# Kernel tuning notes

Hardware: AMD Instinct MI355X
Metric: run time of the kernel (lower is better)

## Reference

```python
"""Two layers of a chunk-causal hybrid streaming encoder, one inference step for two request groups.

Layer 0 (even): differential attention (ALiBi, chunk-causal) and forgetting attention (FoX, per-frame causal)
run as parallel head groups sharing one combined input projection and one output projection.
Layer 1 (odd): chunk-band attention (own chunk + 8 previous chunks) with a learned clipped relative-position bias.
Every layer: sandwich RMSNorm around the mixer and around a squared-ReLU MLP.

Inputs:
  x_prompt     (BATCH, SEQ, D_MODEL)        first SEQ frames of BATCH new streams (positions 0..SEQ-1)
  x_sample     (DEC_BATCH, DEC_SEQ, D_MODEL) next frames of DEC_BATCH running streams (positions PAST_LEN..)
  cache_a_k    (N_EVEN, DEC_BATCH, PAST_LEN, H_A, 2*DK_A)   differential-attention keys (both maps)
  cache_a_v    (N_EVEN, DEC_BATCH, PAST_LEN, H_A, DV_A)
  cache_b_k    (N_EVEN, DEC_BATCH, PAST_LEN, H_B, DK_B)     forgetting-attention keys
  cache_b_v    (N_EVEN, DEC_BATCH, PAST_LEN, H_B, DK_B)
  cache_b_logf (N_EVEN, DEC_BATCH, PAST_LEN, H_B)           per-row log forget values
  cache_c_k    (N_ODD, DEC_BATCH, min(512, PAST_LEN), H_C, HEAD_DIM)  chunk-band key buffer
  cache_c_v    (N_ODD, DEC_BATCH, min(512, PAST_LEN), H_C, HEAD_DIM)
  then the weights.
Output tuple:
  (y_prompt (BATCH, SEQ, D_MODEL), y_sample (DEC_BATCH, DEC_SEQ, D_MODEL),
   new_pa_k (N_EVEN, BATCH, SEQ, H_A, 2*DK_A), new_pa_v (N_EVEN, BATCH, SEQ, H_A, DV_A),
   new_pb_k, new_pb_v (N_EVEN, BATCH, SEQ, H_B, DK_B), new_pb_logf (N_EVEN, BATCH, SEQ, H_B),
   new_pc_k, new_pc_v (N_ODD, BATCH, min(512, SEQ), H_C, HEAD_DIM),
   new_sa_k (N_EVEN, DEC_BATCH, DEC_SEQ, H_A, 2*DK_A), new_sa_v (N_EVEN, DEC_BATCH, DEC_SEQ, H_A, DV_A),
   new_sb_k, new_sb_v (N_EVEN, DEC_BATCH, DEC_SEQ, H_B, DK_B), new_sb_logf (N_EVEN, DEC_BATCH, DEC_SEQ, H_B),
   new_sc_k, new_sc_v (N_ODD, DEC_BATCH, min(512, PAST_LEN), H_C, HEAD_DIM)  updated band buffers)
"""
import math
import jax, jax.numpy as jnp
from jax import lax
import numpy as np

D_MODEL = 1024
BATCH = 4
SEQ = 4096
DEPTH = 2
DEC_BATCH = 8
DEC_SEQ = 64
PAST_LEN = 1024

CHUNK = 64
Q_BLOCK = 128
N_EVEN = (DEPTH + 1) // 2
N_ODD = DEPTH // 2
HEAD_DIM = 64
H_A = 4
DK_A = HEAD_DIM
DV_A = 2 * HEAD_DIM
H_B = 8
DK_B = HEAD_DIM
H_C = D_MODEL // HEAD_DIM
C_PAST_CHUNKS = 8
C_BAND_PAST = C_PAST_CHUNKS * CHUNK
REL_CLIP = 256
D_FF = 4 * D_MODEL
NORM_EPS = 1e-6
A_QK = H_A * 2 * DK_A
A_V = H_A * DV_A
B_QK = H_B * DK_B
D_IN_EVEN = 2 * A_QK + A_V + 3 * B_QK + H_B
D_MIX = A_V + B_QK
NEG_INF = -1e30


def rmsnorm(x, g):
    xf = x.astype(jnp.float32)
    y = xf * lax.rsqrt(jnp.mean(xf * xf, axis=-1, keepdims=True) + NORM_EPS)
    return (y * g.astype(jnp.float32)).astype(x.dtype)


def alibi_slopes():
    return 2.0 ** (-8.0 * jnp.arange(1, H_A + 1, dtype=jnp.float32) / H_A)


def diff_attention(q, k, v, q_pos, k_pos, lam):
    s = jnp.einsum('bqhmd,bkhmd->bmhqk', q, k).astype(jnp.float32) * (DK_A ** -0.5)
    dist = jnp.abs(q_pos[:, None] - k_pos[None, :]).astype(jnp.float32)
    bias = -alibi_slopes()[:, None, None] * dist
    visible = (k_pos[None, :] // CHUNK) <= (q_pos[:, None] // CHUNK)
    p = jax.nn.softmax(jnp.where(visible, s + bias, NEG_INF), axis=-1)
    w = p[:, 0] - lam * p[:, 1]
    return jnp.einsum('bhqk,bkhd->bqhd', w.astype(v.dtype), v)


def forgetting_attention(q, k, v, cum_q, cum_k, q_pos, k_pos):
    s = jnp.einsum('bqhd,bkhd->bhqk', q, k).astype(jnp.float32) * (DK_B ** -0.5)
    decay = jnp.swapaxes(cum_q, 1, 2)[..., :, None] - jnp.swapaxes(cum_k, 1, 2)[..., None, :]
    visible = k_pos[None, :] <= q_pos[:, None]
    p = jax.nn.softmax(jnp.where(visible, s + decay, NEG_INF), axis=-1)
    return jnp.einsum('bhqk,bkhd->bqhd', p.astype(v.dtype), v)


def chunk_band_attention(q, k, v, q_pos, k_pos, table):
    s = jnp.einsum('bqhd,bkhd->bhqk', q, k).astype(jnp.float32) * (HEAD_DIM ** -0.5)
    rel = jnp.clip(q_pos[:, None] - k_pos[None, :], -REL_CLIP, REL_CLIP) + REL_CLIP
    bias = table.astype(jnp.float32)[:, rel]
    qc = q_pos[:, None] // CHUNK
    kc = k_pos[None, :] // CHUNK
    visible = (k_pos[None, :] >= 0) & (kc <= qc) & (kc >= qc - C_PAST_CHUNKS)
    p = jax.nn.softmax(jnp.where(visible, s + bias, NEG_INF), axis=-1)
    return jnp.einsum('bhqk,bkhd->bqhd', p.astype(v.dtype), v)


def diff_lambda(lq1, lk1, lq2, lk2, lam_init):
    f = jnp.float32
    return (jnp.exp(jnp.sum(lq1.astype(f) * lk1.astype(f)))
            - jnp.exp(jnp.sum(lq2.astype(f) * lk2.astype(f))) + lam_init)


def even_project(h, w_in, b_f):
    B, T, _ = h.shape
    z = h @ w_in
    cuts = np.cumsum([A_QK, A_QK, A_V, B_QK, B_QK, B_QK]).tolist()
    qa, ka, va, qb, kb, vb, fz = jnp.split(z, cuts, axis=-1)
    qa = qa.reshape(B, T, H_A, 2, DK_A)
    ka = ka.reshape(B, T, H_A, 2 * DK_A)
    va = va.reshape(B, T, H_A, DV_A)
    qb = qb.reshape(B, T, H_B, DK_B)
    kb = kb.reshape(B, T, H_B, DK_B)
    vb = vb.reshape(B, T, H_B, DK_B)
    logf = jax.nn.log_sigmoid(fz.astype(jnp.float32) + b_f.astype(jnp.float32))
    return qa, ka, va, qb, kb, vb, logf


def even_merge(oa, ob, subln_g, lam_init, w_out):
    B, T = oa.shape[:2]
    oa = rmsnorm(oa, subln_g) * (1.0 - lam_init)
    o = jnp.concatenate([oa.reshape(B, T, A_V), ob.reshape(B, T, B_QK)], axis=-1)
    return o @ w_out


def even_mixer_prompt(h, w_in, b_f, lam, subln_g, lam_init, w_out):
    B, T, _ = h.shape
    qa, ka, va, qb, kb, vb, logf = even_project(h, w_in, b_f)
    cum = jnp.cumsum(logf, axis=1)
    pos = jnp.arange(T, dtype=jnp.int32)
    ka5 = ka.reshape(B, T, H_A, 2, DK_A)

    def block(i):
        start = i * Q_BLOCK
        q_pos = start + jnp.arange(Q_BLOCK, dtype=jnp.int32)
        oa = diff_attention(lax.dynamic_slice_in_dim(qa, start, Q_BLOCK, axis=1), ka5, va, q_pos, pos, lam)
        ob = forgetting_attention(lax.dynamic_slice_in_dim(qb, start, Q_BLOCK, axis=1), kb, vb,
                                  lax.dynamic_slice_in_dim(cum, start, Q_BLOCK, axis=1), cum, q_pos, pos)
        return oa, ob

    oa, ob = lax.map(block, jnp.arange(T // Q_BLOCK, dtype=jnp.int32))
    oa = jnp.moveaxis(oa, 0, 1).reshape(B, T, H_A, DV_A)
    ob = jnp.moveaxis(ob, 0, 1).reshape(B, T, H_B, DK_B)
    return even_merge(oa, ob, subln_g, lam_init, w_out), (ka, va, kb, vb, logf)


def even_mixer_sample(h, c_ka, c_va, c_kb, c_vb, c_logf, w_in, b_f, lam, subln_g, lam_init, w_out):
    B, T, _ = h.shape
    P = c_ka.shape[1]
    qa, ka, va, qb, kb, vb, logf = even_project(h, w_in, b_f)
    ka_all = jnp.concatenate([c_ka, ka], axis=1).reshape(B, P + T, H_A, 2, DK_A)
    va_all = jnp.concatenate([c_va, va], axis=1)
    kb_all = jnp.concatenate([c_kb, kb], axis=1)
    vb_all = jnp.concatenate([c_vb, vb], axis=1)
    cum = jnp.cumsum(jnp.concatenate([c_logf.astype(jnp.float32), logf], axis=1), axis=1)
    q_pos = P + jnp.arange(T, dtype=jnp.int32)
    k_pos = jnp.arange(P + T, dtype=jnp.int32)
    oa = diff_attention(qa, ka_all, va_all, q_pos, k_pos, lam)
    ob = forgetting_attention(qb, kb_all, vb_all, cum[:, P:], cum, q_pos, k_pos)
    return even_merge(oa, ob, subln_g, lam_init, w_out), (ka, va, kb, vb, logf)


def odd_project(h, w_in):
    B, T, _ = h.shape
    q, k, v = jnp.split(h @ w_in, 3, axis=-1)
    return (q.reshape(B, T, H_C, HEAD_DIM), k.reshape(B, T, H_C, HEAD_DIM), v.reshape(B, T, H_C, HEAD_DIM))


def odd_mixer_prompt(h, w_in, table, w_out):
    B, T, _ = h.shape
    q, k, v = odd_project(h, w_in)
    pad = ((0, 0), (C_BAND_PAST, 0), (0, 0), (0, 0))
    kp = jnp.pad(k, pad)
    vp = jnp.pad(v, pad)
    band = C_BAND_PAST + CHUNK

    def chunk_fn(c):
        start = c * CHUNK
        q_pos = start + jnp.arange(CHUNK, dtype=jnp.int32)
        k_pos = start - C_BAND_PAST + jnp.arange(band, dtype=jnp.int32)
        return chunk_band_attention(lax.dynamic_slice_in_dim(q, start, CHUNK, axis=1),
                                    lax.dynamic_slice_in_dim(kp, start, band, axis=1),
                                    lax.dynamic_slice_in_dim(vp, start, band, axis=1),
                                    q_pos, k_pos, table)

    o = lax.map(chunk_fn, jnp.arange(T // CHUNK, dtype=jnp.int32))
    o = jnp.moveaxis(o, 0, 1).reshape(B, T, D_MODEL)
    W = min(C_BAND_PAST, T)
    return o @ w_out, (k[:, T - W:], v[:, T - W:])


def odd_mixer_sample(h, c_k, c_v, past_len, w_in, table, w_out):
    B, T, _ = h.shape
    W = c_k.shape[1]
    q, k, v = odd_project(h, w_in)
    k_all = jnp.concatenate([c_k, k], axis=1)
    v_all = jnp.concatenate([c_v, v], axis=1)
    q_pos = past_len + jnp.arange(T, dtype=jnp.int32)
    k_pos = past_len - W + jnp.arange(W + T, dtype=jnp.int32)
    o = chunk_band_attention(q, k_all, v_all, q_pos, k_pos, table).reshape(B, T, D_MODEL)
    return o @ w_out, (k_all[:, T:], v_all[:, T:])


def squared_relu_mlp(h, w_up, w_down):
    u = jax.nn.relu(h @ w_up)
    return (u * u) @ w_down


def setup_inputs(seed: int = 0) -> dict:
    key = jax.random.key(seed)
    ks = jax.random.split(key, 32)

    def nrm(k, shape, scale=1.0):
        return scale * jax.random.normal(k, shape, jnp.float32)

    w_c = min(C_BAND_PAST, PAST_LEN)
    return {
        'x_prompt': nrm(ks[0], (BATCH, SEQ, D_MODEL)),
        'x_sample': nrm(ks[1], (DEC_BATCH, DEC_SEQ, D_MODEL)),
        'cache_a_k': nrm(ks[2], (N_EVEN, DEC_BATCH, PAST_LEN, H_A, 2 * DK_A)),
        'cache_a_v': nrm(ks[3], (N_EVEN, DEC_BATCH, PAST_LEN, H_A, DV_A)),
        'cache_b_k': nrm(ks[4], (N_EVEN, DEC_BATCH, PAST_LEN, H_B, DK_B)),
        'cache_b_v': nrm(ks[5], (N_EVEN, DEC_BATCH, PAST_LEN, H_B, DK_B)),
        'cache_b_logf': jax.nn.log_sigmoid(2.0 + nrm(ks[6], (N_EVEN, DEC_BATCH, PAST_LEN, H_B), 0.5)),
        'cache_c_k': nrm(ks[7], (N_ODD, DEC_BATCH, w_c, H_C, HEAD_DIM)),
        'cache_c_v': nrm(ks[8], (N_ODD, DEC_BATCH, w_c, H_C, HEAD_DIM)),
        'w_in_even': nrm(ks[9], (N_EVEN, D_MODEL, D_IN_EVEN), D_MODEL ** -0.5),
        'b_forget': 2.0 + nrm(ks[10], (N_EVEN, H_B), 0.1),
        'lam_q1': nrm(ks[11], (N_EVEN, DK_A), 0.1),
        'lam_k1': nrm(ks[12], (N_EVEN, DK_A), 0.1),
        'lam_q2': nrm(ks[13], (N_EVEN, DK_A), 0.1),
        'lam_k2': nrm(ks[14], (N_EVEN, DK_A), 0.1),
        'subln_g': 1.0 + nrm(ks[15], (N_EVEN, DV_A), 0.05),
        'w_out_even': nrm(ks[16], (N_EVEN, D_MIX, D_MODEL), D_MIX ** -0.5),
        'w_in_odd': nrm(ks[17], (N_ODD, D_MODEL, 3 * D_MODEL), D_MODEL ** -0.5),
        'rel_bias': nrm(ks[18], (N_ODD, H_C, 2 * REL_CLIP + 1), 0.5),
        'w_out_odd': nrm(ks[19], (N_ODD, D_MODEL, D_MODEL), D_MODEL ** -0.5),
        'g_pre_mix': 1.0 + nrm(ks[20], (DEPTH, D_MODEL), 0.05),
        'g_post_mix': 1.0 + nrm(ks[21], (DEPTH, D_MODEL), 0.05),
        'g_pre_ffn': 1.0 + nrm(ks[22], (DEPTH, D_MODEL), 0.05),
        'g_post_ffn': 1.0 + nrm(ks[23], (DEPTH, D_MODEL), 0.05),
        'w_ffn_up': nrm(ks[24], (DEPTH, D_MODEL, D_FF), D_MODEL ** -0.5),
        'w_ffn_down': nrm(ks[25], (DEPTH, D_FF, D_MODEL), D_FF ** -0.5),
    }


def reference(x_prompt, x_sample, cache_a_k, cache_a_v, cache_b_k, cache_b_v, cache_b_logf,
              cache_c_k, cache_c_v, w_in_even, b_forget, lam_q1, lam_k1, lam_q2, lam_k2,
              subln_g, w_out_even, w_in_odd, rel_bias, w_out_odd, g_pre_mix, g_post_mix,
              g_pre_ffn, g_post_ffn, w_ffn_up, w_ffn_down):
    past_len = cache_b_logf.shape[2]
    xp, xs = x_prompt, x_sample
    even_p, even_s, odd_p, odd_s = [], [], [], []
    for l in range(DEPTH):
        hp = rmsnorm(xp, g_pre_mix[l])
        hs = rmsnorm(xs, g_pre_mix[l])
        if l % 2 == 0:
            e = l // 2
            lam_init = 0.8 - 0.6 * math.exp(-0.3 * l)
            lam = diff_lambda(lam_q1[e], lam_k1[e], lam_q2[e], lam_k2[e], lam_init)
            mp, rp = even_mixer_prompt(hp, w_in_even[e], b_forget[e], lam, subln_g[e], lam_init, w_out_even[e])
            ms, rs = even_mixer_sample(hs, cache_a_k[e], cache_a_v[e], cache_b_k[e], cache_b_v[e], cache_b_logf[e],
                                       w_in_even[e], b_forget[e], lam, subln_g[e], lam_init, w_out_even[e])
            even_p.append(rp)
            even_s.append(rs)
        else:
            o = l // 2
            mp, rp = odd_mixer_prompt(hp, w_in_odd[o], rel_bias[o], w_out_odd[o])
            ms, rs = odd_mixer_sample(hs, cache_c_k[o], cache_c_v[o], past_len, w_in_odd[o], rel_bias[o], w_out_odd[o])
            odd_p.append(rp)
            odd_s.append(rs)
        xp = xp + rmsnorm(mp, g_post_mix[l])
        xs = xs + rmsnorm(ms, g_post_mix[l])
        xp = xp + rmsnorm(squared_relu_mlp(rmsnorm(xp, g_pre_ffn[l]), w_ffn_up[l], w_ffn_down[l]), g_post_ffn[l])
        xs = xs + rmsnorm(squared_relu_mlp(rmsnorm(xs, g_pre_ffn[l]), w_ffn_up[l], w_ffn_down[l]), g_post_ffn[l])

    new_pa_k = jnp.stack([r[0] for r in even_p])
    new_pa_v = jnp.stack([r[1] for r in even_p])
    new_pb_k = jnp.stack([r[2] for r in even_p])
    new_pb_v = jnp.stack([r[3] for r in even_p])
    new_pb_logf = jnp.stack([r[4] for r in even_p])
    new_pc_k = jnp.stack([r[0] for r in odd_p])
    new_pc_v = jnp.stack([r[1] for r in odd_p])
    new_sa_k = jnp.stack([r[0] for r in even_s])
    new_sa_v = jnp.stack([r[1] for r in even_s])
    new_sb_k = jnp.stack([r[2] for r in even_s])
    new_sb_v = jnp.stack([r[3] for r in even_s])
    new_sb_logf = jnp.stack([r[4] for r in even_s])
    new_sc_k = jnp.stack([r[0] for r in odd_s])
    new_sc_v = jnp.stack([r[1] for r in odd_s])
    return (xp, xs, new_pa_k, new_pa_v, new_pb_k, new_pb_v, new_pb_logf, new_pc_k, new_pc_v,
            new_sa_k, new_sa_v, new_sb_k, new_sb_v, new_sb_logf, new_sc_k, new_sc_v)
```

## Files before the change

kernel.hip:

```cpp
#include <hip/hip_runtime.h>
#include <hip/hip_cooperative_groups.h>
#include <cstdio>
#include <cstdint>
namespace cg = cooperative_groups;
#ifndef MK_ONE_LAUNCH
#define MK_ONE_LAUNCH 1
#endif
namespace pg8 {
#define PG8_LAS __attribute__((address_space(3)))
typedef unsigned short bf16_t;
typedef short bf16x8 __attribute__((ext_vector_type(8)));
typedef float f32x4 __attribute__((ext_vector_type(4)));
typedef unsigned u32x4 __attribute__((ext_vector_type(4)));
constexpr int BM = 256, BK = 64, HALF = 128, HTB = HALF * BK * 2  , STAGE_BYTES = 8 * HTB, NXCD = 8, WGM = 8;

__host__ __device__ __forceinline__ int lds_byte(int r, int c) { const int st = (r >> 4) * 2 + (c >> 5), rr = r & 15, cc = c & 31, ob = rr * 64 + cc * 2; return st * 1024 + (ob ^ (((ob >> 9) & 1) << 5)); }
__host__ __device__ __forceinline__ void stage_rc(int b, int& R, int& C) { const int st = b / 1024, sb = b % 1024, swz = sb ^ (((sb >> 9) & 1) << 5); R = (st >> 1) * 16 + swz / 64; C = (st & 1) * 32 + (swz % 64) / 2; }
__host__ __device__ __forceinline__ int perm32(int rho) { const int n = rho >> 4, i = rho & 15; return 8 * (i >> 2) + 4 * n + (i & 3); }

struct Unit { int pm, pn; };
struct Gemm { const bf16_t* A; const bf16_t* Bt; int M, N, K; };

struct StaticOrder {
    int nM, nN, nwg, G, c;
    __host__ __device__ void init(int M, int N, int G_, int c_) { nM = M / BM; nN = N / BM; nwg = nM * nN; G = G_; c = c_; }
    __host__ __device__ bool next(int i, Unit& u) const {
        const long L = (long)i * G + c; if (L >= nwg) return false;
        int wgid = (int)L; { const int q = nwg / NXCD, r = nwg % NXCD, xcd = wgid % NXCD, off = wgid / NXCD; wgid = (xcd < r ? xcd * (q + 1) : r * (q + 1) + (xcd - r) * q) + off; }
        const int nig = WGM * nN, gid = wgid / nig, fm = gid * WGM, gsz = (nM - fm) < WGM ? (nM - fm) : WGM;
        u.pm = fm + ((wgid % nig) % gsz); u.pn = (wgid % nig) / gsz; return true;
    }
    __device__ __forceinline__ void a_ready(const Unit&) const {}
    __device__ __forceinline__ void done(const Unit&) const {}
};

__device__ __forceinline__ unsigned cvt_pk_bf16(float lo, float hi) { unsigned r; asm volatile("v_cvt_pk_bf16_f32 %0, %1, %2" : "=v"(r) : "v"(lo), "v"(hi)); return r; }
typedef float f32x2 __attribute__((ext_vector_type(2)));
template <class Epi, class Sched, bool ALIGN_EPI = false, bool SP2 = false>
__device__ __forceinline__ void gemm_phase(PG8_LAS unsigned char* lds, const Gemm g, const Sched& S, const Epi& E) {
    int tid_l = threadIdx.x; asm volatile("" : "+v"(tid_l));
    const int tid = tid_l, wid = __builtin_amdgcn_readfirstlane(tid >> 6), lane = tid & 63, wr = wid >> 2, wc = wid & 3, fr = lane & 15, fq = lane >> 4;
    const int K = g.K, nt = K / BK;
    unsigned voffA[2], voffB[2];
#pragma unroll
    for (int i = 0; i < 2; ++i) { int R, C; stage_rc(tid * 16 + i * 8192, R, C); const int Rb = Epi::PERM ? ((R & ~31) + perm32(R & 31)) : R;
        voffA[i] = (unsigned)(R * K + C) * 2u; voffB[i] = (unsigned)(Rb * K + C) * 2u; }
    const size_t kstep = (size_t)(BK * 2);
    const size_t hstep = (size_t)HALF * K * 2;
    const size_t tstep = 2 * hstep;
    const unsigned ldsw = (unsigned)wid * 1024u;
    const int aoff = lds_byte(wr * 64 + fr, fq * 8), boff = lds_byte(wc * 32 + fr, fq * 8);
#define PG8_SA(b, h) (((b) * 2 + (h)) * HTB)
#define PG8_SB(b, h) ((4 + (b) * 2 + (h)) * HTB)
#define PG8_STAGE(bufoff, gbase, voff) do { _Pragma("unroll") for (int _i = 0; _i < 2; ++_i) \
        __builtin_amdgcn_global_load_lds((const unsigned*)((const char*)(gbase) + (voff)[_i]), (PG8_LAS unsigned*)(lds + (bufoff) + ldsw + _i * 8192), 16, 0, 0); } while (0)
#define PG8_LDA(dst, b, h) do { _Pragma("unroll") for (int m = 0; m < 4; ++m) _Pragma("unroll") for (int k = 0; k < 2; ++k) dst[m][k] = *(const PG8_LAS bf16x8*)(lds + PG8_SA(b, h) + aoff + m * 2048 + k * 1024); } while (0)
#define PG8_LDB(dst, b, h) do { _Pragma("unroll") for (int n = 0; n < 2; ++n) _Pragma("unroll") for (int k = 0; k < 2; ++k) dst[n][k] = *(const PG8_LAS bf16x8*)(lds + PG8_SB(b, h) + boff + n * 2048 + k * 1024); } while (0)
#define PG8_MMA(ai, bj, At, Bt) do { __builtin_amdgcn_s_setprio(1); _Pragma("unroll") for (int m = 0; m < 4; ++m) _Pragma("unroll") for (int n = 0; n < 2; ++n) _Pragma("unroll") for (int k = 0; k < 2; ++k) \
        acc[ai][bj][m][n] = __builtin_amdgcn_mfma_f32_16x16x32_bf16(Bt[n][k], At[m][k], acc[ai][bj][m][n], 0, 0, 0); __builtin_amdgcn_s_setprio(0); } while (0)
#define PG8_WAIT_V(n) asm volatile("s_waitcnt vmcnt(" #n ")" ::: "memory")
#define PG8_WAIT_L(n) asm volatile("s_waitcnt lgkmcnt(" #n ")" ::: "memory")
#define PG8_BAR __builtin_amdgcn_s_barrier()
#define PG8_SCHED __builtin_amdgcn_sched_barrier(0)
    Unit cur, nxt; int ui = 0;
    if (!S.next(0, cur)) return;
    f32x4 acc[2][2][4][2];
#pragma unroll
    for (int a = 0; a < 2; ++a)
#pragma unroll
        for (int b = 0; b < 2; ++b)
#pragma unroll
            for (int m = 0; m < 4; ++m)
#pragma unroll
                for (int n = 0; n < 2; ++n) acc[a][b][m][n] = (f32x4){0.f, 0.f, 0.f, 0.f};
    bf16x8 At[4][2], B0[2][2], B1[2][2];
    const char* cA = (const char*)g.A + (size_t)cur.pm * tstep; const char* cB = (const char*)g.Bt + (size_t)cur.pn * tstep;
    S.a_ready(cur);
    if constexpr (SP2) {
        PG8_STAGE(PG8_SB(0, 0), cB, voffB); PG8_STAGE(PG8_SB(0, 1), cB + hstep, voffB); PG8_STAGE(PG8_SA(0, 0), cA, voffA); PG8_STAGE(PG8_SA(0, 1), cA + hstep, voffA);
        if (wr == 1) PG8_BAR;
        PG8_WAIT_V(2); PG8_BAR;
        PG8_STAGE(PG8_SB(1, 0), cB + kstep, voffB); PG8_STAGE(PG8_SA(1, 0), cA + kstep, voffA); PG8_STAGE(PG8_SB(1, 1), cB + hstep + kstep, voffB);
        PG8_WAIT_V(6); PG8_BAR;
    } else {
        PG8_STAGE(PG8_SB(0, 0), cB, voffB); PG8_STAGE(PG8_SA(0, 0), cA, voffA); PG8_STAGE(PG8_SB(0, 1), cB + hstep, voffB); PG8_STAGE(PG8_SA(0, 1), cA + hstep, voffA);
        if (wr == 1) PG8_BAR;
        PG8_WAIT_V(4); PG8_BAR;
        PG8_STAGE(PG8_SB(1, 0), cB + kstep, voffB); PG8_STAGE(PG8_SA(1, 0), cA + kstep, voffA); PG8_STAGE(PG8_SB(1, 1), cB + hstep + kstep, voffB);
        PG8_WAIT_V(6); PG8_BAR;
    }
    for (;;) {
        const bool has_next = S.next(ui + 1, nxt);
        const char* nA = has_next ? (const char*)g.A + (size_t)nxt.pm * tstep : cA; const char* nB = has_next ? (const char*)g.Bt + (size_t)nxt.pn * tstep : cB;
        for (int t = 0; t < nt; t += 2) {
            const bool last = (t == nt - 2);
            const char* a1 = cA + (size_t)(t + 1) * kstep;
            const char* a2 = last ? nA : cA + (size_t)(t + 2) * kstep; const char* b2 = last ? nB : cB + (size_t)(t + 2) * kstep;
            const char* a3 = a2 + kstep; const char* b3 = b2 + kstep;
            if (last && has_next) S.a_ready(nxt);
            if constexpr (SP2) {
            PG8_LDB(B0, 0, 0); PG8_LDB(B1, 0, 1); PG8_SCHED; PG8_LDA(At, 0, 0); PG8_STAGE(PG8_SA(1, 1), a1 + hstep, voffA);
            PG8_WAIT_V(8); PG8_WAIT_L(0); PG8_BAR; PG8_MMA(0, 0, At, B0); PG8_MMA(0, 1, At, B1); PG8_BAR; PG8_SCHED;
            PG8_LDA(At, 0, 1); PG8_STAGE(PG8_SB(0, 0), b2, voffB); PG8_STAGE(PG8_SB(0, 1), b2 + hstep, voffB); PG8_STAGE(PG8_SA(0, 0), a2, voffA);
            PG8_WAIT_V(8); PG8_WAIT_L(0); PG8_BAR; PG8_MMA(1, 0, At, B0); PG8_MMA(1, 1, At, B1); PG8_BAR; PG8_SCHED;
            PG8_LDB(B0, 1, 0); PG8_LDB(B1, 1, 1); PG8_SCHED; PG8_LDA(At, 1, 0); PG8_STAGE(PG8_SA(0, 1), a2 + hstep, voffA);
            PG8_WAIT_V(8); PG8_WAIT_L(0); PG8_BAR; PG8_MMA(0, 0, At, B0); PG8_MMA(0, 1, At, B1); PG8_BAR; PG8_SCHED;
            PG8_LDA(At, 1, 1); PG8_STAGE(PG8_SB(1, 0), b3, voffB); PG8_STAGE(PG8_SB(1, 1), b3 + hstep, voffB); PG8_STAGE(PG8_SA(1, 0), a3, voffA);
            PG8_WAIT_V(8); PG8_WAIT_L(0); PG8_BAR; PG8_MMA(1, 0, At, B0); PG8_MMA(1, 1, At, B1); PG8_BAR; PG8_SCHED;
            } else {
            PG8_LDB(B0, 0, 0); PG8_SCHED; PG8_LDA(At, 0, 0); PG8_STAGE(PG8_SA(1, 1), a1 + hstep, voffA);
            PG8_WAIT_L(8); PG8_BAR; PG8_WAIT_L(0); PG8_MMA(0, 0, At, B0); PG8_BAR; PG8_SCHED;
            PG8_LDB(B1, 0, 1); PG8_STAGE(PG8_SB(0, 0), b2, voffB);
            PG8_BAR; PG8_WAIT_L(0); PG8_MMA(0, 1, At, B1); PG8_BAR;
            PG8_LDA(At, 0, 1); PG8_STAGE(PG8_SA(0, 0), a2, voffA);
            PG8_BAR; PG8_WAIT_L(0); PG8_MMA(1, 0, At, B0); PG8_BAR; PG8_SCHED;
            PG8_STAGE(PG8_SB(0, 1), b2 + hstep, voffB);
            PG8_WAIT_V(6); PG8_BAR; PG8_MMA(1, 1, At, B1); PG8_BAR;
            PG8_LDB(B0, 1, 0); PG8_SCHED; PG8_LDA(At, 1, 0); PG8_STAGE(PG8_SA(0, 1), a2 + hstep, voffA);
            PG8_WAIT_L(8); PG8_BAR; PG8_WAIT_L(0); PG8_MMA(0, 0, At, B0); PG8_BAR; PG8_SCHED;
            PG8_LDB(B1, 1, 1); PG8_STAGE(PG8_SB(1, 0), b3, voffB);
            PG8_BAR; PG8_WAIT_L(0); PG8_MMA(0, 1, At, B1); PG8_BAR;
            PG8_LDA(At, 1, 1); PG8_STAGE(PG8_SA(1, 0), a3, voffA);
            PG8_BAR; PG8_WAIT_L(0); PG8_MMA(1, 0, At, B0); PG8_BAR; PG8_SCHED;
            PG8_STAGE(PG8_SB(1, 1), b3 + hstep, voffB);
            PG8_WAIT_V(6); PG8_BAR; PG8_MMA(1, 1, At, B1); PG8_BAR;
            }
        }
        if constexpr (ALIGN_EPI) { if (wr == 0) PG8_BAR; }
        if constexpr (!Epi::AFTER_DRAIN) { E(acc, cur, wr, wc, fr, fq); S.done(cur); }
        if (!has_next) break;
#pragma unroll
        for (int a = 0; a < 2; ++a)
#pragma unroll
            for (int b = 0; b < 2; ++b)
#pragma unroll
                for (int m = 0; m < 4; ++m)
#pragma unroll
                    for (int n = 0; n < 2; ++n) acc[a][b][m][n] = (f32x4){0.f, 0.f, 0.f, 0.f};
        cur = nxt; cA = nA; cB = nB; ++ui;
        if constexpr (ALIGN_EPI) { if (wr == 1) PG8_BAR; }
    }
    PG8_WAIT_V(0);
    if constexpr (!ALIGN_EPI) { if (wr == 0) PG8_BAR; }
    PG8_BAR;
    if constexpr (Epi::AFTER_DRAIN) { E.fused(acc, cur, wr, wc, fr, fq, lds, wid, lane); S.done(cur); }
#undef PG8_SA
#undef PG8_SB
#undef PG8_STAGE
#undef PG8_LDA
#undef PG8_LDB
#undef PG8_MMA
#undef PG8_WAIT_V
#undef PG8_WAIT_L
#undef PG8_BAR
#undef PG8_SCHED
}
}

typedef unsigned short bf16_t;
typedef short bf16x8 __attribute__((ext_vector_type(8)));
typedef short s16x4 __attribute__((ext_vector_type(4)));
typedef float f32x4 __attribute__((ext_vector_type(4)));
typedef float f32x2 __attribute__((ext_vector_type(2)));
typedef float f32x16 __attribute__((ext_vector_type(16)));
typedef unsigned u32x4 __attribute__((ext_vector_type(4)));
typedef unsigned u32x2 __attribute__((ext_vector_type(2)));
#define LAS __attribute__((address_space(3)))
#define DI __device__ __forceinline__

constexpr int DM = 1024, FF = 4096, MP = 16384, MS = 512, MT = MP + MS, SEQ = 4096, PAST = 1024, DSEQ = 64;
constexpr int ZP = 3072;
constexpr float LOG2E = 1.4426950408889634f;
constexpr float C2 = 0.125f * LOG2E;
constexpr float EPS = 1e-6f;
constexpr size_t O_YP = 0, O_YS = O_YP + (size_t)MP * DM, O_PAK = O_YS + (size_t)MS * DM, O_PAV = O_PAK + (size_t)MP * 512, O_PBK = O_PAV + (size_t)MP * 512,
                 O_PBV = O_PBK + (size_t)MP * 512, O_PBL = O_PBV + (size_t)MP * 512, O_PCK = O_PBL + (size_t)MP * 8, O_PCV = O_PCK + (size_t)4 * 512 * 1024,
                 O_SAK = O_PCV + (size_t)4 * 512 * 1024, O_SAV = O_SAK + (size_t)MS * 512, O_SBK = O_SAV + (size_t)MS * 512, O_SBV = O_SBK + (size_t)MS * 512,
                 O_SBL = O_SBV + (size_t)MS * 512, O_SCK = O_SBL + (size_t)MS * 8, O_SCV = O_SCK + (size_t)8 * 512 * 1024, O_END = O_SCV + (size_t)8 * 512 * 1024;
static_assert(O_END == 64622592, "output size");
constexpr size_t MiB = 1u << 20;
constexpr size_t WS_WINE = 1 * MiB, WS_WOUTE = 7 * MiB, WS_WINO = 9 * MiB, WS_WOUTO = 15 * MiB, WS_WUP = 17 * MiB  , WS_WDN = 33 * MiB  ;
constexpr size_t WS_XN = 49 * MiB, WS_Y = 82 * MiB, WS_CUMP = 115 * MiB, WS_CUMS = WS_CUMP + 524288, WS_Z = 116 * MiB, WS_ATT = 215 * MiB, WS_H = 116 * MiB, WS_END = 248 * MiB;
enum { I_XP = 0, I_XS, I_CAK, I_CAV, I_CBK, I_CBV, I_CBL, I_CCK, I_CCV, I_WINE, I_BF, I_LQ1, I_LK1, I_LQ2, I_LK2, I_SUBG, I_WOUTE, I_WINO, I_REL, I_WOUTO,
       I_GPM, I_GQM, I_GPF, I_GQF, I_WUP, I_WDN, N_IN };
constexpr int NWAVES = 8, NTHR = 512;
constexpr int LDS_BYTES = 147456;

struct Args { const float* in[N_IN]; float* out; unsigned char* ws; int ph_lo, ph_hi; };
typedef const __attribute__((address_space(4))) Args* ArgsP;
DI int launder(int v) { asm volatile("" : "+s"(v)); return v; }
DI ArgsP fresh_args() { ArgsP p = (ArgsP)__builtin_amdgcn_kernarg_segment_ptr(); asm volatile("" : "+s"(p)); return p; }

DI float wave_sum(float v) {
#pragma unroll
    for (int o = 1; o < 64; o <<= 1) v += __shfl_xor(v, o);
    return v;
}
DI unsigned pk2(float lo, float hi) { typedef __bf16 b2 __attribute__((ext_vector_type(2))); f32x2 v = {lo, hi}; b2 b = __builtin_convertvector(v, b2); return __builtin_bit_cast(unsigned, b); }
DI float bf2f(unsigned short h) { return __uint_as_float(((unsigned)h) << 16); }

template <int MODE> struct EpiX {
    static constexpr bool PERM = true, AFTER_DRAIN = false;
    bf16_t* O; int ldc; float* out;
    __device__ __forceinline__ void operator()(const pg8::f32x4 (&acc)[2][2][4][2], const pg8::Unit& u, int wr, int wc, int fr, int fq) const {
        const unsigned loff = (unsigned)(fr * ldc + 8 * fq) * 2u;
        char* ub = (char*)O + ((size_t)(u.pm * 256 + wr * 64) * ldc + u.pn * 256 + wc * 32) * 2;
        float sc = 1.f; char* fb = nullptr; unsigned floff = 0; int fpitch = 0; bool smp3 = false;
        if (MODE == 2) {
            const int seg = u.pn >> 1; fpitch = 512; floff = (unsigned)(fr * 512 + 8 * fq) * 4u;
            if (seg == 0 || seg == 3) sc = C2;
            else {
                const bool smp = u.pm >= 64;
                const size_t off = seg == 1 ? (smp ? O_SAK : O_PAK) : seg == 2 ? (smp ? O_SAV : O_PAV) : seg == 4 ? (smp ? O_SBK : O_PBK) : (smp ? O_SBV : O_PBV);
                fb = (char*)(out + off + (size_t)((smp ? u.pm - 64 : u.pm) * 256 + wr * 64) * 512 + (u.pn & 1) * 256 + wc * 32);
            }
        } else if (MODE == 3) {
            const int seg = u.pn >> 2; fpitch = 1024; floff = (unsigned)(fr * 1024 + 8 * fq) * 4u;
            if (seg == 0) sc = C2;
            else if (u.pm >= 64) { smp3 = true; fb = (char*)(out + (seg == 1 ? O_SCK : O_SCV) + (size_t)(((u.pm - 64) * 4 + wr) * 512 + 448) * 1024 + (u.pn & 3) * 256 + wc * 32); }
            else if ((u.pm & 15) >= 14) fb = (char*)(out + (seg == 1 ? O_PCK : O_PCV) + (size_t)((u.pm >> 4) * 512 + ((u.pm & 15) - 14) * 256 + wr * 64) * 1024 + (u.pn & 3) * 256 + wc * 32);
        }
#pragma unroll
        for (int ai = 0; ai < 2; ++ai)
#pragma unroll
            for (int m = 0; m < 4; ++m) {
                char* rb = ub + (size_t)(ai * 128 + m * 16) * ldc * 2;
                char* frb = nullptr;
                if (MODE >= 2 && fb) frb = fb + (size_t)((MODE == 3 && smp3) ? (ai * 1024 + m * 16) : (ai * 128 + m * 16)) * fpitch * 4;
#pragma unroll
                for (int bj = 0; bj < 2; ++bj) {
                    pg8::f32x4 v0 = acc[ai][bj][m][0], v1 = acc[ai][bj][m][1];
                    if (MODE >= 2 && frb) { *(pg8::f32x4*)(frb + bj * 512 + floff) = v0; *(pg8::f32x4*)(frb + bj * 512 + 16 + floff) = v1; }
                    if (MODE == 1) {
#pragma unroll
                        for (int e = 0; e < 4; ++e) { float a = fmaxf(v0[e], 0.f), b = fmaxf(v1[e], 0.f); v0[e] = a * a; v1[e] = b * b; }
                    }
                    if (MODE >= 2) { v0 = v0 * sc; v1 = v1 * sc; }
                    pg8::u32x4 w; w.x = pg8::cvt_pk_bf16(v0[0], v0[1]); w.y = pg8::cvt_pk_bf16(v0[2], v0[3]); w.z = pg8::cvt_pk_bf16(v1[0], v1[1]); w.w = pg8::cvt_pk_bf16(v1[2], v1[3]);
                    *(pg8::u32x4*)(rb + bj * 256 + loff) = w;
                }
                asm volatile("" ::: "memory");
            }
    }
};

namespace att {
constexpr int KP = 272, VP = 320;
constexpr int KT_B = 64 * KP, VT_B = 64 * VP;
constexpr int OFF_K = 0, OFF_V = 2 * KT_B, OFF_CUM = 2 * KT_B + 2 * VT_B  , OFF_TBL = OFF_CUM + 1024, OFF_END = OFF_TBL + 2 * 640 * 4;
static_assert(OFF_END <= 131072 && 65536 <= OFF_CUM, "attention LDS map");
struct Job {
    const bf16_t* q;
    const float* kc; const float* vc; int cpitch; int nc;
    const bf16_t* kz; const bf16_t* vz;
    int kt_lo, kt_hi, qpos0, kpos0, nq_sub;
    const float* cum; int cum_hs;
    const float* tbl;
    bf16_t* o;
    float slope2; const float* subg;
};
#define MFMA32(a, b, c) __builtin_amdgcn_mfma_f32_32x32x16_bf16((a), (b), (c), 0, 0, 0)
DI u32x4 pack8(const f32x4 a, const f32x4 b) { u32x4 r; r.x = pk2(a[0], a[1]); r.y = pk2(a[2], a[3]); r.z = pk2(b[0], b[1]); r.w = pk2(b[2], b[3]); return r; }
DI s16x4 vtr(const LAS unsigned char* p) { typedef short v4 __attribute__((ext_vector_type(4))); return __builtin_bit_cast(s16x4, __builtin_amdgcn_ds_read_tr16_b64_v4i16((LAS v4*)p)); }

DI void load_tile(const Job& J, int kt, int srow, int sch, u32x4& r0, u32x4& r1, u32x4& r2, u32x4& r3) {
    if (kt >= J.nc) {
        const size_t o0 = (size_t)((kt - J.nc) * 64 + srow) * ZP + sch * 8, o1 = o0 + (size_t)32 * ZP;
        r0 = *(const u32x4*)(J.kz + o0); r1 = *(const u32x4*)(J.kz + o1); r2 = *(const u32x4*)(J.vz + o0); r3 = *(const u32x4*)(J.vz + o1);
    }
}
DI void store_tile(const Job& J, int kt, int buf, int srow, int sch, u32x4& r0, u32x4& r1, u32x4& r2, u32x4& r3, LAS unsigned char* lds) {
    if (kt < J.nc) {
        const size_t o0 = (size_t)(kt * 64 + srow) * J.cpitch + sch * 8, o1 = o0 + (size_t)32 * J.cpitch;
        r0 = pack8(*(const f32x4*)(J.kc + o0), *(const f32x4*)(J.kc + o0 + 4)); r1 = pack8(*(const f32x4*)(J.kc + o1), *(const f32x4*)(J.kc + o1 + 4));
        r2 = pack8(*(const f32x4*)(J.vc + o0), *(const f32x4*)(J.vc + o0 + 4)); r3 = pack8(*(const f32x4*)(J.vc + o1), *(const f32x4*)(J.vc + o1 + 4));
    }
    LAS unsigned char* kb = lds + OFF_K + buf * KT_B + srow * KP + sch * 16; LAS unsigned char* vb = lds + OFF_V + buf * VT_B + srow * VP + sch * 16;
    *(LAS u32x4*)kb = r0; *(LAS u32x4*)(kb + 32 * KP) = r1; *(LAS u32x4*)vb = r2; *(LAS u32x4*)(vb + 32 * VP) = r3;
}

template <int MODE> DI Job make_job(int s_) {
    const int s = launder(s_);
    ArgsP a = fresh_args(); Job J{};
    const bf16_t* z = (const bf16_t*)(a->ws + WS_Z); bf16_t* attb = (bf16_t*)(a->ws + WS_ATT);
    if (MODE < 2) {
        const int qcol = MODE == 0 ? 0 : 1536, kcol = MODE == 0 ? 512 : 2048, vcol = MODE == 0 ? 1024 : 2560, ocol = MODE == 0 ? 0 : 512;
        if (s < 512) {
            const int j = s & 255, u = (s >> 8) ? (j >> 4) : 31 - (j >> 4), bh = j & 15, b = bh >> 2, hh = bh & 3;
            const size_t row0 = (size_t)b * SEQ + 128 * u, rb = (size_t)b * SEQ;
            J.nc = 0; J.kt_lo = 0; J.kt_hi = 2 * u + 1; J.qpos0 = 128 * u; J.kpos0 = 0; J.nq_sub = 4;
            J.q = z + row0 * ZP + qcol + hh * 128; J.kz = z + rb * ZP + kcol + hh * 128; J.vz = z + rb * ZP + vcol + hh * 128; J.o = attb + row0 * DM + ocol + hh * 128;
            J.slope2 = exp2f(-2.f * (float)(hh + 1)) * LOG2E;
            J.cum = (const float*)(a->ws + WS_CUMP) + (size_t)(b * 8 + 2 * hh) * 4096; J.cum_hs = 4096;
        } else {
            const int jj = s - 512, b = jj >> 2, hh = jj & 3; const size_t row0 = (size_t)MP + b * DSEQ;
            J.nc = 16; J.cpitch = 512; J.kt_lo = 0; J.kt_hi = 16; J.qpos0 = PAST; J.kpos0 = 0; J.nq_sub = 2;
            J.q = z + row0 * ZP + qcol + hh * 128; J.kz = z + row0 * ZP + kcol + hh * 128; J.vz = z + row0 * ZP + vcol + hh * 128; J.o = attb + row0 * DM + ocol + hh * 128;
            J.kc = a->in[MODE == 0 ? I_CAK : I_CBK] + (size_t)b * PAST * 512 + hh * 128; J.vc = a->in[MODE == 0 ? I_CAV : I_CBV] + (size_t)b * PAST * 512 + hh * 128;
            J.slope2 = exp2f(-2.f * (float)(hh + 1)) * LOG2E;
            J.cum = (const float*)(a->ws + WS_CUMS) + (size_t)(b * 8 + 2 * hh) * 1088; J.cum_hs = 1088;
        }
        J.subg = a->in[I_SUBG];
    } else {
        if (s < 1024) {
            const int bh = s & 31, b = bh >> 3, hp = bh & 7, u = s >> 5; const size_t row0 = (size_t)b * SEQ + 128 * u, rb = (size_t)b * SEQ;
            J.q = z + row0 * ZP + hp * 128; J.kz = z + rb * ZP + 1024 + hp * 128; J.vz = z + rb * ZP + 2048 + hp * 128; J.o = attb + row0 * DM + hp * 128;
            J.nc = 0; J.kt_lo = 2 * u - 8 > 0 ? 2 * u - 8 : 0; J.kt_hi = 2 * u + 1; J.qpos0 = 128 * u; J.kpos0 = 0; J.nq_sub = 4; J.tbl = a->in[I_REL] + (size_t)(2 * hp) * 513;
        } else {
            const int id = s - 1024, b = id >> 3, hp = id & 7; const size_t row0 = (size_t)MP + b * DSEQ;
            J.q = z + row0 * ZP + hp * 128; J.kz = z + row0 * ZP + 1024 + hp * 128; J.vz = z + row0 * ZP + 2048 + hp * 128; J.o = attb + row0 * DM + hp * 128;
            J.kc = a->in[I_CCK] + (size_t)b * 512 * 1024 + hp * 128; J.vc = a->in[I_CCV] + (size_t)b * 512 * 1024 + hp * 128; J.cpitch = 1024; J.nc = 8;
            J.kt_lo = 0; J.kt_hi = 8; J.qpos0 = PAST; J.kpos0 = 512; J.nq_sub = 2; J.tbl = a->in[I_REL] + (size_t)(2 * hp) * 513;
        }
    }
    return J;
}

template <int MODE>
DI void attn_unit(LAS unsigned char* lds, const int slot) {
    constexpr int NDB = (MODE == 0) ? 4 : 2;
    int tid_l = threadIdx.x; asm volatile("" : "+v"(tid_l));
    const int tid = tid_l, lane = tid & 63, wid = __builtin_amdgcn_readfirstlane(tid >> 6);
    const int qs = wid >> 1, half = wid & 1, r32 = lane & 31, hi = lane >> 5;
    const int srow = tid >> 4, sch = tid & 15;
    const int qin = (32 * qs + r32) & 63;
    bool active; int qc_w, kc0, kt, nt, qk0;
    bf16x8 qr[4];
    u32x4 r0 = {0u, 0u, 0u, 0u}, r1 = r0, r2 = r0, r3 = r0; float cumv = 0.f;
    __syncthreads();
    {
        const Job J = make_job<MODE>(slot);
        active = qs < J.nq_sub; qc_w = (J.qpos0 + 32 * qs) >> 6; kc0 = J.kpos0 >> 6; kt = J.kt_lo; nt = J.kt_hi - J.kt_lo + 1; qk0 = J.qpos0 - J.kpos0;
        if (MODE == 2) {
            for (int e = tid; e < 1280; e += NTHR) { const int hs = e >= 640 ? 1 : 0, idx = e - hs * 640, rel = idx - 63, c = (rel > 256 ? 256 : rel) + 256;
                ((LAS float*)(lds + OFF_TBL))[e] = J.tbl[hs * 513 + c] * LOG2E; }
        }
        const bf16_t* qp = J.q + (size_t)((active ? 32 * qs : 0) + r32) * ZP + half * 64 + 8 * hi;
#pragma unroll
        for (int d0 = 0; d0 < 4; ++d0) qr[d0] = *(const bf16x8*)(qp + 16 * d0);
        load_tile(J, kt, srow, sch, r0, r1, r2, r3);
        if (MODE == 1 && tid < 128) cumv = J.cum[(size_t)(tid >> 6) * J.cum_hs + kt * 64 + (tid & 63)];
        store_tile(J, kt, 0, srow, sch, r0, r1, r2, r3, lds);
        if (MODE == 1 && tid < 128) ((LAS float*)(lds + OFF_CUM))[tid] = cumv;
    }
    f32x16 o[NDB];
#pragma unroll
    for (int d = 0; d < NDB; ++d)
#pragma unroll
        for (int i = 0; i < 16; ++i) o[d][i] = 0.f;
    float m_run = -INFINITY, l_run = 0.f;
    __syncthreads();
    const int b16 = (lane >> 4) & 1, q4 = (lane & 15) >> 2, p4 = lane & 3;
    const int vcol0 = (MODE == 0) ? 0 : 64 * half;
    for (int it = 0; it < nt; ++it, ++kt) {
        const int buf = it & 1; const bool more = it + 1 < nt;
        float slope2 = 0.f;
        {
            const Job J = make_job<MODE>(slot);
            if (more) { load_tile(J, kt + 1, srow, sch, r0, r1, r2, r3); if (MODE == 1 && tid < 128) cumv = J.cum[(size_t)(tid >> 6) * J.cum_hs + (kt + 1) * 64 + (tid & 63)]; }
            if (MODE == 0) slope2 = J.slope2;
        }
        const int kc = kc0 + kt;
        const bool vis = active && kc <= qc_w && (MODE != 2 || kc >= qc_w - 8);
        if (vis) {
            const LAS unsigned char* Kb = lds + OFF_K + buf * KT_B + r32 * KP + half * 128 + hi * 16;
            f32x16 p0, p1;
#pragma unroll
            for (int i = 0; i < 16; ++i) { p0[i] = 0.f; p1[i] = 0.f; }
#pragma unroll
            for (int d0 = 0; d0 < 4; ++d0) {
                const bf16x8 kf0 = *(const LAS bf16x8*)(Kb + d0 * 32), kf1 = *(const LAS bf16x8*)(Kb + 32 * KP + d0 * 32);
                p0 = MFMA32(kf0, qr[d0], p0); p1 = MFMA32(kf1, qr[d0], p1);
            }
            const int qk = qk0 + 32 * qs + r32 - kt * 64 - 4 * hi;
            if (MODE == 0) {
                const float qrel = (float)qk;
#pragma unroll
                for (int i = 0; i < 16; ++i) { const float ci = (float)((i & 3) + 8 * (i >> 2));
                    p0[i] = fmaf(-slope2, fabsf(qrel - ci), p0[i]); p1[i] = fmaf(-slope2, fabsf(qrel - 32.f - ci), p1[i]); }
            } else if (MODE == 1) {
                const LAS float* ct = (const LAS float*)(lds + OFF_CUM) + buf * 128 + half * 64 + 4 * hi;
#pragma unroll
                for (int g = 0; g < 4; ++g) { const f32x4 c0 = *(const LAS f32x4*)(ct + 8 * g), c1 = *(const LAS f32x4*)(ct + 32 + 8 * g);
#pragma unroll
                    for (int e = 0; e < 4; ++e) { p0[4 * g + e] -= c0[e]; p1[4 * g + e] -= c1[e]; } }
                if (kc == qc_w) {
#pragma unroll
                    for (int i = 0; i < 16; ++i) { const int kin = (i & 3) + 8 * (i >> 2) + 4 * hi; if (kin > qin) p0[i] = -INFINITY; if (kin + 32 > qin) p1[i] = -INFINITY; }
                }
            } else {
                const LAS float* tb = (const LAS float*)(lds + OFF_TBL) + half * 640 + (qk + 63 - 59);
#pragma unroll
                for (int i = 0; i < 16; ++i) { const int ci = (i & 3) + 8 * (i >> 2); p0[i] += tb[59 - ci]; p1[i] += tb[59 - 32 - ci]; }
            }
            float mx = fmaxf(p0[0], p1[0]);
#pragma unroll
            for (int i = 1; i < 16; ++i) mx = fmaxf(mx, fmaxf(p0[i], p1[i]));
            mx = fmaxf(mx, __shfl_xor(mx, 32));
            const float m_new = fmaxf(m_run, mx), alpha = __builtin_amdgcn_exp2f(m_run - m_new);
            m_run = m_new; l_run *= alpha;
#pragma unroll
            for (int d = 0; d < NDB; ++d)
#pragma unroll
                for (int i = 0; i < 16; ++i) o[d][i] *= alpha;
            float ls = 0.f;
#pragma unroll
            for (int i = 0; i < 16; ++i) { p0[i] = __builtin_amdgcn_exp2f(p0[i] - m_new); p1[i] = __builtin_amdgcn_exp2f(p1[i] - m_new); ls += p0[i] + p1[i]; }
            l_run += ls;
            bf16x8 pf[4];
            { u32x4 t;
              t.x = pk2(p0[0], p0[1]); t.y = pk2(p0[2], p0[3]); t.z = pk2(p0[4], p0[5]); t.w = pk2(p0[6], p0[7]); pf[0] = __builtin_bit_cast(bf16x8, t);
              t.x = pk2(p0[8], p0[9]); t.y = pk2(p0[10], p0[11]); t.z = pk2(p0[12], p0[13]); t.w = pk2(p0[14], p0[15]); pf[1] = __builtin_bit_cast(bf16x8, t);
              t.x = pk2(p1[0], p1[1]); t.y = pk2(p1[2], p1[3]); t.z = pk2(p1[4], p1[5]); t.w = pk2(p1[6], p1[7]); pf[2] = __builtin_bit_cast(bf16x8, t);
              t.x = pk2(p1[8], p1[9]); t.y = pk2(p1[10], p1[11]); t.z = pk2(p1[12], p1[13]); t.w = pk2(p1[14], p1[15]); pf[3] = __builtin_bit_cast(bf16x8, t); }
            const LAS unsigned char* Vb = lds + OFF_V + buf * VT_B + (4 * hi + q4) * VP + (vcol0 + 16 * b16 + 4 * p4) * 2;
#pragma unroll
            for (int ks = 0; ks < 4; ++ks) {
#pragma unroll
                for (int d = 0; d < NDB; ++d) {
                    const LAS unsigned char* a = Vb + (16 * ks) * VP + d * 64;
                    const s16x4 lo = vtr(a), hv = vtr(a + 8 * VP);
                    const bf16x8 vf = __builtin_shufflevector(lo, hv, 0, 1, 2, 3, 4, 5, 6, 7);
                    o[d] = MFMA32(vf, pf[ks], o[d]);
                }
                __builtin_amdgcn_sched_barrier(0);
            }
        }
        if (more) {
            const Job J = make_job<MODE>(slot);
            store_tile(J, kt + 1, buf ^ 1, srow, sch, r0, r1, r2, r3, lds); if (MODE == 1 && tid < 128) ((LAS float*)(lds + OFF_CUM))[(buf ^ 1) * 128 + tid] = cumv;
        }
        __syncthreads();
    }
    const float l_tot = l_run + __shfl_xor(l_run, 32);
    const float inv = active ? 1.f / l_tot : 0.f;
    if (MODE != 0) {
        if (active) {
            const Job J = make_job<MODE>(slot);
            bf16_t* op = J.o + (size_t)(32 * qs + r32) * DM + half * 64 + 4 * hi;
#pragma unroll
            for (int d = 0; d < NDB; ++d)
#pragma unroll
                for (int g = 0; g < 4; ++g) { u32x2 w; w.x = pk2(o[d][4 * g] * inv, o[d][4 * g + 1] * inv); w.y = pk2(o[d][4 * g + 2] * inv, o[d][4 * g + 3] * inv);
                    *(u32x2*)(op + 32 * d + 8 * g) = w; }
        }
    } else {
        LAS float* ex = (LAS float*)lds + qs * 4096 + lane;
        if (active && half == 1) {
#pragma unroll
            for (int d = 0; d < NDB; ++d)
#pragma unroll
                for (int i = 0; i < 16; ++i) ex[(d * 16 + i) * 64] = o[d][i] * inv;
        }
        __syncthreads();
        if (active && half == 0) {
            const Job J = make_job<MODE>(slot);
            ArgsP a = fresh_args();
            const float lam = expf(wave_sum(a->in[I_LQ1][lane] * a->in[I_LK1][lane])) - expf(wave_sum(a->in[I_LQ2][lane] * a->in[I_LK2][lane])) + 0.2f;
            float ss = 0.f;
#pragma unroll
            for (int d = 0; d < NDB; ++d)
#pragma unroll
                for (int i = 0; i < 16; ++i) { const float v = o[d][i] * inv - lam * ex[(d * 16 + i) * 64]; o[d][i] = v; ss += v * v; }
            ss += __shfl_xor(ss, 32);
            const float rs = rsqrtf(ss * (1.f / 128.f) + EPS) * 0.8f;
            bf16_t* op = J.o + (size_t)(32 * qs + r32) * DM + 4 * hi;
#pragma unroll
            for (int d = 0; d < NDB; ++d)
#pragma unroll
                for (int g = 0; g < 4; ++g) { const f32x4 gg = *(const f32x4*)(J.subg + 32 * d + 8 * g + 4 * hi);
                    u32x2 w; w.x = pk2(o[d][4 * g] * rs * gg[0], o[d][4 * g + 1] * rs * gg[1]); w.y = pk2(o[d][4 * g + 2] * rs * gg[2], o[d][4 * g + 3] * rs * gg[3]);
                    *(u32x2*)(op + 32 * d + 8 * g) = w; }
        }
    }
}
}

#define LDS_WAIT() asm volatile("s_waitcnt lgkmcnt(0)" ::: "memory")
DI void transpose_item(const float* W, int ldw, int K, int nblk, bf16_t* WT, LAS float* scr, int item, int lane) {
    const int kb = item / nblk, nb = item - kb * nblk, k0 = 64 * kb, n0 = 32 * nb;
#pragma unroll 8
    for (int i = 0; i < 32; ++i) { const int kk = 2 * i + (lane >> 5); scr[kk * 33 + (lane & 31)] = W[(size_t)(k0 + kk) * ldw + n0 + (lane & 31)]; }
    LDS_WAIT();
    const int c = lane & 7;
#pragma unroll
    for (int j = 0; j < 4; ++j) { const int n = (lane >> 3) + 8 * j; const LAS float* s = scr + (8 * c) * 33 + n;
        u32x4 o; o.x = pk2(s[0 * 33], s[1 * 33]); o.y = pk2(s[2 * 33], s[3 * 33]); o.z = pk2(s[4 * 33], s[5 * 33]); o.w = pk2(s[6 * 33], s[7 * 33]);
        *(u32x4*)(WT + (size_t)(n0 + n) * K + k0 + 8 * c) = o; }
    LDS_WAIT();
}
DI float log_sigmoid(float x) { return fminf(x, 0.f) - log1pf(expf(-fabsf(x))); }

DI void prologue_phase(LAS unsigned char* lds, ArgsP a, int tid, int lane, int wave) {
    unsigned char* ws = a->ws;
    const int gw = launder((int)blockIdx.x) * NWAVES + wave, NGW = launder((int)gridDim.x) * NWAVES;
    {
        LAS float* scr = (LAS float*)(lds + wave * 8448);
        constexpr int I_IN = 16 * 96, I_O = 16 * 32, I_UP = 16 * 128, I_DN = 64 * 32;
        constexpr int NITEMS = 2 * I_IN + 2 * I_O + 2 * I_UP + 2 * I_DN;
        for (int it = gw; it < NITEMS; it += NGW) {
            int r = it;
            if (r < I_IN) { transpose_item(a->in[I_WINE], 3080, 1024, 96, (bf16_t*)(ws + WS_WINE), scr, r, lane); continue; } r -= I_IN;
            if (r < I_IN) { transpose_item(a->in[I_WINO], 3072, 1024, 96, (bf16_t*)(ws + WS_WINO), scr, r, lane); continue; } r -= I_IN;
            if (r < I_O) { transpose_item(a->in[I_WOUTE], 1024, 1024, 32, (bf16_t*)(ws + WS_WOUTE), scr, r, lane); continue; } r -= I_O;
            if (r < I_O) { transpose_item(a->in[I_WOUTO], 1024, 1024, 32, (bf16_t*)(ws + WS_WOUTO), scr, r, lane); continue; } r -= I_O;
            if (r < 2 * I_UP) { const int l = r / I_UP; transpose_item(a->in[I_WUP] + (size_t)l * 1024 * 4096, 4096, 1024, 128, (bf16_t*)(ws + WS_WUP + l * 8 * MiB), scr, r - l * I_UP, lane); continue; } r -= 2 * I_UP;
            { const int l = r / I_DN; transpose_item(a->in[I_WDN] + (size_t)l * 4096 * 1024, 1024, 4096, 32, (bf16_t*)(ws + WS_WDN + l * 8 * MiB), scr, r - l * I_DN, lane); }
        }
    }
    {
        const size_t per_b = (size_t)448 * 1024 / 4, total = 2 * 8 * per_b;
        for (size_t i = (size_t)blockIdx.x * NTHR + tid; i < total; i += (size_t)gridDim.x * NTHR) {
            const int kv = (int)(i / (8 * per_b)); const size_t r = i - (size_t)kv * 8 * per_b; const int b = (int)(r / per_b); const size_t e = r - (size_t)b * per_b;
            const f32x4* src = (const f32x4*)(a->in[kv ? I_CCV : I_CCK] + (size_t)b * 512 * 1024 + 64 * 1024) + e;
            f32x4* dst = (f32x4*)(a->out + (kv ? O_SCV : O_SCK) + (size_t)b * 512 * 1024) + e;
            *dst = *src;
        }
    }
    LAS float* wf = (LAS float*)(lds + 98304);
    __syncthreads();
    for (int e = tid; e < 8192; e += NTHR) { const int k = e >> 3, o = e & 7; wf[o * 1024 + k] = a->in[I_WINE][(size_t)k * 3080 + 3072 + o]; }
    __syncthreads();
    const float* gp = a->in[I_GPM]; bf16_t* xn = (bf16_t*)(ws + WS_XN);
    f32x4 g[4];
#pragma unroll
    for (int j = 0; j < 4; ++j) g[j] = ((const f32x4*)gp)[lane + 64 * j];
    for (int m = gw; m < MT; m += NGW) {
        const float* xr = m < MP ? a->in[I_XP] + (size_t)m * DM : a->in[I_XS] + (size_t)(m - MP) * DM;
        f32x4 v[4]; float ss = 0.f;
#pragma unroll
        for (int j = 0; j < 4; ++j) { v[j] = ((const f32x4*)xr)[lane + 64 * j]; ss += (v[j].x * v[j].x + v[j].y * v[j].y) + (v[j].z * v[j].z + v[j].w * v[j].w); }
#pragma unroll
        for (int j = 0; j < 4; ++j) ((f32x4*)(a->out + (size_t)m * DM))[lane + 64 * j] = v[j];
        const float rstd = rsqrtf(wave_sum(ss) * (1.f / DM) + EPS);
#pragma unroll
        for (int j = 0; j < 4; ++j) { v[j] = v[j] * rstd * g[j]; u32x2 w; w.x = pk2(v[j].x, v[j].y); w.y = pk2(v[j].z, v[j].w); ((u32x2*)(xn + (size_t)m * DM))[lane + 64 * j] = w; }
        float mine = 0.f;
#pragma unroll
        for (int o = 0; o < 8; ++o) { float acc = 0.f;
#pragma unroll
            for (int j = 0; j < 4; ++j) { const f32x4 w = *(const LAS f32x4*)(wf + o * 1024 + 4 * (lane + 64 * j)); acc += (v[j].x * w.x + v[j].y * w.y) + (v[j].z * w.z + v[j].w * w.w); }
            acc = wave_sum(acc); if (lane == o) mine = acc; }
        if (lane < 8) { const float lf = log_sigmoid(mine + a->in[I_BF][lane]);
            if (m < MP) a->out[O_PBL + (size_t)m * 8 + lane] = lf; else a->out[O_SBL + (size_t)(m - MP) * 8 + lane] = lf; }
    }
}

DI void scan_seq(ArgsP a, int seq, int lane) {
    float* cump = (float*)(a->ws + WS_CUMP); float* cums = (float*)(a->ws + WS_CUMS);
    const bool smp = seq >= 32; const int s = smp ? seq - 32 : seq, b = s >> 3, h = s & 7, n = smp ? 17 : 64, i0 = lane * n;
    const float* src0 = smp ? a->in[I_CBL] + (size_t)b * 1024 * 8 + h : a->out + O_PBL + (size_t)b * 4096 * 8 + h;
    const float* src1 = a->out + O_SBL + (size_t)b * 64 * 8 + h;
    float* dst = smp ? cums + (size_t)(b * 8 + h) * 1088 : cump + (size_t)(b * 8 + h) * 4096;
    float tot = 0.f;
    for (int i = 0; i < n; ++i) { const int idx = i0 + i; tot += (smp && idx >= 1024) ? src1[(size_t)(idx - 1024) * 8] : src0[(size_t)idx * 8]; }
    float x = tot;
#pragma unroll
    for (int o = 1; o < 64; o <<= 1) { const float t = __shfl_up(x, o); if (lane >= o) x += t; }
    float run = x - tot;
    for (int i = 0; i < n; ++i) { const int idx = i0 + i; run += (smp && idx >= 1024) ? src1[(size_t)(idx - 1024) * 8] : src0[(size_t)idx * 8]; dst[idx] = run * LOG2E; }
}

DI void rows_phase(ArgsP a, const float* gpost, const float* gnext, int lane, int wave) {
    const bf16_t* Y = (const bf16_t*)(a->ws + WS_Y); bf16_t* xn = (bf16_t*)(a->ws + WS_XN);
    const int gw = launder((int)blockIdx.x) * NWAVES + wave, NGW = launder((int)gridDim.x) * NWAVES;
    for (int m = gw; m < MT; m += NGW) {
        f32x4 y[4], x[4]; float ss = 0.f;
#pragma unroll
        for (int j = 0; j < 4; ++j) { const u32x2 w = ((const u32x2*)(Y + (size_t)m * DM))[lane + 64 * j];
            y[j].x = __uint_as_float(w.x << 16); y[j].y = __uint_as_float(w.x & 0xffff0000u); y[j].z = __uint_as_float(w.y << 16); y[j].w = __uint_as_float(w.y & 0xffff0000u);
            ss += (y[j].x * y[j].x + y[j].y * y[j].y) + (y[j].z * y[j].z + y[j].w * y[j].w);
            x[j] = ((const f32x4*)(a->out + (size_t)m * DM))[lane + 64 * j]; }
        const float rstd = rsqrtf(wave_sum(ss) * (1.f / DM) + EPS);
        float s2 = 0.f;
#pragma unroll
        for (int j = 0; j < 4; ++j) { const f32x4 g = ((const f32x4*)gpost)[lane + 64 * j]; x[j] = x[j] + y[j] * rstd * g;
            ((f32x4*)(a->out + (size_t)m * DM))[lane + 64 * j] = x[j]; s2 += (x[j].x * x[j].x + x[j].y * x[j].y) + (x[j].z * x[j].z + x[j].w * x[j].w); }
        if (gnext) {
            const float r2 = rsqrtf(wave_sum(s2) * (1.f / DM) + EPS);
#pragma unroll
            for (int j = 0; j < 4; ++j) { const f32x4 g = ((const f32x4*)gnext)[lane + 64 * j]; const f32x4 h = x[j] * r2 * g;
                u32x2 w; w.x = pk2(h.x, h.y); w.y = pk2(h.z, h.w); ((u32x2*)(xn + (size_t)m * DM))[lane + 64 * j] = w; }
        }
    }
}

DI void attn_even_phase(LAS unsigned char* lds) {
    const int bx = launder((int)blockIdx.x), G = launder((int)gridDim.x);
#ifndef T_NO_M0
    for (int s = bx; s < 544; s += G) att::attn_unit<0>(lds, s);
#endif
    for (int i = 0;; ++i) {
        int s = i * G + bx;
        if (G == 256 && i == 2) s = (bx >= 32 && bx < 64) ? 512 + bx - 32 : 544;
        if (s >= 544) break;
#ifndef T_NO_M1
        att::attn_unit<1>(lds, s);
#endif
    }
}
DI void attn_odd_phase(LAS unsigned char* lds) {
    const int bx = launder((int)blockIdx.x), G = launder((int)gridDim.x);
    for (int s = bx; s < 1088; s += G) att::attn_unit<2>(lds, s);
}

typedef unsigned short bf16;
#define XB_TMO      128
#define XB_XCNT(j)  (256  + 64 * (j))
#define XB_XSUB(j)  (1280 + 64 * (j))
#define XB_XGEN(j)  (2304 + 64 * (j))
#define XB_TOP      3328
#define XB_TOPGEN   3392
#define XCD_BAR_WORDS 3456
#define XB_SPIN_CAP (1u << 18)

__device__ __forceinline__ unsigned xb_ld(unsigned* p)              { return __hip_atomic_load(p, __ATOMIC_RELAXED, __HIP_MEMORY_SCOPE_AGENT); }
__device__ __forceinline__ unsigned xb_add(unsigned* p, unsigned v) { return __hip_atomic_fetch_add(p, v, __ATOMIC_RELAXED, __HIP_MEMORY_SCOPE_AGENT); }
__device__ __forceinline__ unsigned xb_xcc_id() { return (unsigned)__builtin_amdgcn_s_getreg((3 << 11) | 20) & 0xFu; }
#define XB_SPIN(cond, bar) do { unsigned _sp = 0; while (cond) { __builtin_amdgcn_s_sleep(1); \
    if ((++_sp & 255u) == 0u) { if (xb_ld(&(bar)[XB_TMO])) break; if (_sp > XB_SPIN_CAP) { atomicAdd(&(bar)[XB_TMO], 1u); break; } } } } while (0)

struct XcdBarrier {
    unsigned* bar; unsigned x;
    volatile LAS unsigned* st;
};

__device__ __forceinline__ XcdBarrier xcd_barrier_post(unsigned* bar, volatile LAS unsigned* st) {
    XcdBarrier b; b.bar = bar; b.x = xb_xcc_id(); b.st = st;
    if (threadIdx.x == 0) (void)xb_add(&bar[XB_XCNT(b.x)], 1u);
    return b;
}
__device__ __forceinline__ void xcd_barrier_complete(unsigned* bar, unsigned x, unsigned& nloc, unsigned& nx) {
    const unsigned G = gridDim.x * gridDim.y * gridDim.z;
    unsigned sum, cnt, mine, sp = 0u;
    for (;;) {
        sum = 0u; cnt = 0u; mine = 0u;
#pragma unroll
        for (unsigned j = 0; j < 16; ++j) { const unsigned c = xb_ld(&bar[XB_XCNT(j)]); sum += c; cnt += (c > 0u) ? 1u : 0u; mine = (j == x) ? c : mine; }
        if (sum == G) break;
        __builtin_amdgcn_s_sleep(1);
        if ((++sp & 255u) == 0u) { if (xb_ld(&bar[XB_TMO])) break; if (sp > XB_SPIN_CAP) { atomicAdd(&bar[XB_TMO], 1u); break; } }
    }
    nloc = mine > 0u ? mine : 1u; nx = cnt > 0u ? cnt : 1u;
}

__device__ __forceinline__ void xcd_barrier(const XcdBarrier& b) {
    asm volatile("s_waitcnt vmcnt(0)" ::: "memory");
    __syncthreads();
    if (threadIdx.x == 0) {
        unsigned* bar = b.bar;
        __builtin_amdgcn_s_waitcnt(0);
        unsigned nloc = b.st[0], nx = b.st[1];
        if (nloc == 0u) { xcd_barrier_complete(bar, b.x, nloc, nx); b.st[0] = nloc; b.st[1] = nx; }
        const unsigned old = xb_add(&bar[XB_XSUB(b.x)], 1u);
        const unsigned gen = old / nloc;
        if (old + 1u == (gen + 1u) * nloc) {
            __builtin_amdgcn_fence(__ATOMIC_RELEASE, "agent");
            asm volatile("s_waitcnt vmcnt(0)" ::: "memory");
            const unsigned og = xb_add(&bar[XB_TOP], 1u);
            const unsigned tg = og / nx;
            if (og + 1u == (tg + 1u) * nx) xb_add(&bar[XB_TOPGEN], 1u);
            else XB_SPIN(xb_ld(&bar[XB_TOPGEN]) == tg, bar);
            __builtin_amdgcn_fence(__ATOMIC_ACQUIRE, "agent");
            xb_add(&bar[XB_XGEN(b.x)], 1u);
            asm volatile("s_waitcnt vmcnt(0)" ::: "memory");
        } else {
            XB_SPIN(xb_ld(&bar[XB_XGEN(b.x)]) == gen, bar);
            __builtin_amdgcn_fence(__ATOMIC_ACQUIRE, "agent");
            asm volatile("s_waitcnt vmcnt(0)" ::: "memory");
        }
    }
    __syncthreads();
}

template <int PH_LO, int PH_HI>
__global__ void __launch_bounds__(NTHR, 2) fwd_kernel(Args a_unused) {
    extern __shared__ __attribute__((aligned(16))) unsigned char lds_raw[];
    LAS unsigned char* lds = (LAS unsigned char*)lds_raw;
    cg::grid_group grid = cg::this_grid();
    constexpr bool ONE = (PH_HI - PH_LO) > 1;
    if (ONE) {
        { int t0 = threadIdx.x; if (t0 < 64) ((LAS unsigned*)(lds + 131072))[t0] = 0u; }
        __syncthreads();
        ArgsP a0 = fresh_args();
        (void)xcd_barrier_post((unsigned*)a0->ws, (volatile LAS unsigned*)(lds + 131072 + 32));
    }
#define IN(k) (PH_LO <= (k) && (k) < PH_HI)
#define SEAM(k) do { if (IN(k) && IN((k) + 1)) { if ((k) == PH_LO) grid.sync(); else { ArgsP ab = fresh_args(); XcdBarrier bb; bb.bar = (unsigned*)ab->ws; bb.x = xb_xcc_id(); bb.st = (volatile LAS unsigned*)(lds + 131072 + 32); xcd_barrier(bb); } } } while (0)
#define PHASE_ARGS int tid = threadIdx.x; asm volatile("" : "+v"(tid)); const int lane = tid & 63, wave = __builtin_amdgcn_readfirstlane(tid >> 6); (void)lane; (void)wave; ArgsP a = fresh_args(); unsigned char* ws = a->ws; (void)ws; const int bx_ = launder((int)blockIdx.x), G_ = launder((int)gridDim.x); (void)bx_; (void)G_
    if (IN(0)) { PHASE_ARGS; prologue_phase(lds, a, tid, lane, wave); __syncthreads(); }
    SEAM(0);
#pragma unroll
    for (int l = 0; l < 2; ++l) {
        const int p = l * 7;
        if (IN(p + 1)) {
            PHASE_ARGS;
            if (l == 0) {
                if (bx_ >= 64 && bx_ < 76) scan_seq(a, (bx_ - 64) * 8 + wave, lane);
                else if (G_ < 76 && bx_ == 0) { for (int q = wave; q < 96; q += NWAVES) scan_seq(a, q, lane); }
                __syncthreads();
                pg8::Gemm g{(const bf16_t*)(ws + WS_XN), (const bf16_t*)(ws + WS_WINE), MT, 3072, DM}; pg8::StaticOrder S; S.init(MT, 3072, G_, bx_);
                EpiX<2> E{(bf16_t*)(ws + WS_Z), ZP, a->out};
                pg8::gemm_phase<EpiX<2>, pg8::StaticOrder, true, true>(lds, g, S, E);
            } else {
                pg8::Gemm g{(const bf16_t*)(ws + WS_XN), (const bf16_t*)(ws + WS_WINO), MT, 3072, DM}; pg8::StaticOrder S; S.init(MT, 3072, G_, bx_);
                EpiX<3> E{(bf16_t*)(ws + WS_Z), ZP, a->out};
                pg8::gemm_phase<EpiX<3>, pg8::StaticOrder, true, true>(lds, g, S, E);
            }
        }
        SEAM(p + 1);
        if (IN(p + 2)) {
#ifndef T_NO_EVEN
            if (l == 0) attn_even_phase(lds);
#endif
#ifndef T_NO_ODD
            if (l == 1) attn_odd_phase(lds);
#endif
            __syncthreads(); }
        SEAM(p + 2);
        if (IN(p + 3)) {
            PHASE_ARGS;
            pg8::Gemm g{(const bf16_t*)(ws + WS_ATT), (const bf16_t*)(ws + (l == 0 ? WS_WOUTE : WS_WOUTO)), MT, DM, DM}; pg8::StaticOrder S; S.init(MT, DM, G_, bx_);
            EpiX<0> E{(bf16_t*)(ws + WS_Y), DM, nullptr};
            pg8::gemm_phase<EpiX<0>, pg8::StaticOrder, true, true>(lds, g, S, E);
        }
        SEAM(p + 3);
        if (IN(p + 4)) { PHASE_ARGS; rows_phase(a, a->in[I_GQM] + l * DM, a->in[I_GPF] + l * DM, lane, wave); }
        SEAM(p + 4);
        if (IN(p + 5)) {
            PHASE_ARGS;
            pg8::Gemm g{(const bf16_t*)(ws + WS_XN), (const bf16_t*)(ws + WS_WUP + l * 8 * MiB), MT, FF, DM}; pg8::StaticOrder S; S.init(MT, FF, G_, bx_);
            EpiX<1> E{(bf16_t*)(ws + WS_H), FF, nullptr};
            pg8::gemm_phase<EpiX<1>, pg8::StaticOrder, true, true>(lds, g, S, E);
        }
        SEAM(p + 5);
        if (IN(p + 6)) {
            PHASE_ARGS;
            pg8::Gemm g{(const bf16_t*)(ws + WS_H), (const bf16_t*)(ws + WS_WDN + l * 8 * MiB), MT, DM, FF}; pg8::StaticOrder S; S.init(MT, DM, G_, bx_);
            EpiX<0> E{(bf16_t*)(ws + WS_Y), DM, nullptr};
            pg8::gemm_phase<EpiX<0>, pg8::StaticOrder, true, true>(lds, g, S, E);
        }
        SEAM(p + 6);
        if (IN(p + 7)) { PHASE_ARGS; rows_phase(a, a->in[I_GQF] + l * DM, l == 0 ? a->in[I_GPM] + DM : nullptr, lane, wave); }
        SEAM(p + 7);
    }
#undef IN
#undef SEAM
}

#if MK_ONE_LAUNCH
#define KFN (fwd_kernel<0, 15>)
#else
#define KFN (fwd_kernel<0, 1>)
typedef void (*kfn_t)(Args);
static kfn_t kfns[15] = {fwd_kernel<0, 1>, fwd_kernel<1, 2>, fwd_kernel<2, 3>, fwd_kernel<3, 4>, fwd_kernel<4, 5>, fwd_kernel<5, 6>, fwd_kernel<6, 7>, fwd_kernel<7, 8>,
                         fwd_kernel<8, 9>, fwd_kernel<9, 10>, fwd_kernel<10, 11>, fwd_kernel<11, 12>, fwd_kernel<12, 13>, fwd_kernel<13, 14>, fwd_kernel<14, 15>};
#endif
extern "C" void kernel_launch(void* const* d_in, const int* in_sizes, int n_in, void* d_out, int out_size, void* d_ws, size_t ws_size, hipStream_t stream) {
    static int grid = 0;
    if (grid == 0) {
        if (n_in != N_IN || (size_t)out_size != O_END || ws_size < WS_END) { fprintf(stderr, "kernel_launch: unexpected shapes (n_in %d out %d ws %zu)\n", n_in, out_size, ws_size); grid = -1; return; }
        int dev = 0, cus = 0, per_cu = 0;
        (void)hipGetDevice(&dev); (void)hipDeviceGetAttribute(&cus, hipDeviceAttributeMultiprocessorCount, dev);
        if (hipFuncSetAttribute((const void*)KFN, hipFuncAttributeMaxDynamicSharedMemorySize, LDS_BYTES) != hipSuccess) { fprintf(stderr, "kernel_launch: hipFuncSetAttribute failed\n"); grid = -1; return; }
#if !MK_ONE_LAUNCH
        for (int k = 1; k < 15; ++k) (void)hipFuncSetAttribute((const void*)kfns[k], hipFuncAttributeMaxDynamicSharedMemorySize, LDS_BYTES);
#endif
        (void)hipOccupancyMaxActiveBlocksPerMultiprocessor(&per_cu, (const void*)KFN, NTHR, LDS_BYTES);
        if (per_cu < 1) per_cu = 1;
        (void)hipGetLastError();
        grid = cus * per_cu;
        fprintf(stderr, "kernel_launch: grid %d (cus %d x %d)\n", grid, cus, per_cu);
    }
    if (grid < 0) return;
    Args a{};
    for (int i = 0; i < N_IN; ++i) a.in[i] = (const float*)d_in[i];
    a.out = (float*)d_out; a.ws = (unsigned char*)d_ws;
#if MK_ONE_LAUNCH
    if (hipMemsetAsync(d_ws, 0, 16384, stream) != hipSuccess) { fprintf(stderr, "kernel_launch: memset failed\n"); return; }
    a.ph_lo = 0; a.ph_hi = 15;
    void* args[] = {&a};
    hipError_t e = hipLaunchCooperativeKernel((const void*)KFN, dim3(grid), dim3(NTHR), args, LDS_BYTES, stream);
    if (e != hipSuccess) fprintf(stderr, "cooperative launch failed: %s (grid %d)\n", hipGetErrorString(e), grid);
#else
    for (int k = 0; k < 15; ++k) { a.ph_lo = k; a.ph_hi = k + 1; hipLaunchKernelGGL(kfns[k], dim3(grid), dim3(NTHR), LDS_BYTES, stream, a); }
#endif
}
```

Measured before the change: 1.757 ms.

## Unroll attention loop with deeper prefetch, lazy softmax rescale, split-K sample GEMMs

The attention inner loop is unrolled by two and K/V tiles are prefetched two steps ahead using a second register set. Bias terms are now written straight into the MFMA accumulators, and the online-softmax rescale is skipped unless the running max grows past a threshold. The small sample-row slices of the out-projection and FFN-down GEMMs move to a separate split-K MFMA routine whose partial sums are reduced in the row-norm phase, so the big GEMMs cover only the prompt rows. The workspace weight layout is rearranged and a phase-duplication timing macro is added, which raises register pressure, code size and numerical-range risk from the lazy rescale.

Result: faster. 1.680 ms (-4.4%).

```diff
diff --git a/kernel.hip b/kernel.hip
--- a/kernel.hip
+++ b/kernel.hip
@@ -179,7 +179,9 @@
                  O_SBL = O_SBV + (size_t)MS * 512, O_SCK = O_SBL + (size_t)MS * 8, O_SCV = O_SCK + (size_t)8 * 512 * 1024, O_END = O_SCV + (size_t)8 * 512 * 1024;
 static_assert(O_END == 64622592, "output size");
 constexpr size_t MiB = 1u << 20;
-constexpr size_t WS_WINE = 1 * MiB, WS_WOUTE = 7 * MiB, WS_WINO = 9 * MiB, WS_WOUTO = 15 * MiB, WS_WUP = 17 * MiB  , WS_WDN = 33 * MiB  ;
+constexpr size_t WS_WINE = 1 * MiB, WS_WOUTE = 7 * MiB, WS_WUP0 = 9 * MiB, WS_WDN0 = 17 * MiB, WS_WINO = 25 * MiB, WS_WOUTO = 31 * MiB, WS_WUP1 = 33 * MiB, WS_WDN1 = 41 * MiB;
+constexpr size_t WS_PART_DN = 1 * MiB;
+constexpr size_t WS_PART_OUT = 116 * MiB;
 constexpr size_t WS_XN = 49 * MiB, WS_Y = 82 * MiB, WS_CUMP = 115 * MiB, WS_CUMS = WS_CUMP + 524288, WS_Z = 116 * MiB, WS_ATT = 215 * MiB, WS_H = 116 * MiB, WS_END = 248 * MiB;
 enum { I_XP = 0, I_XS, I_CAK, I_CAV, I_CBK, I_CBV, I_CBL, I_CCK, I_CCV, I_WINE, I_BF, I_LQ1, I_LK1, I_LQ2, I_LK2, I_SUBG, I_WOUTE, I_WINO, I_REL, I_WOUTO,
        I_GPM, I_GQM, I_GPF, I_GQF, I_WUP, I_WDN, N_IN };
@@ -326,10 +328,11 @@
     const int qin = (32 * qs + r32) & 63;
     bool active; int qc_w, kc0, kt, nt, qk0;
     bf16x8 qr[4];
-    u32x4 r0 = {0u, 0u, 0u, 0u}, r1 = r0, r2 = r0, r3 = r0; float cumv = 0.f;
+    u32x4 r0 = {0u, 0u, 0u, 0u}, r1 = r0, r2 = r0, r3 = r0, n0 = r0, n1 = r0, n2 = r0, n3 = r0; float cumv = 0.f, cumn = 0.f;
     __syncthreads();
+    Job J = make_job<MODE>(slot);
+    const float slope2 = J.slope2;
     {
-        const Job J = make_job<MODE>(slot);
         active = qs < J.nq_sub; qc_w = (J.qpos0 + 32 * qs) >> 6; kc0 = J.kpos0 >> 6; kt = J.kt_lo; nt = J.kt_hi - J.kt_lo + 1; qk0 = J.qpos0 - J.kpos0;
         if (MODE == 2) {
             for (int e = tid; e < 1280; e += NTHR) { const int hs = e >= 640 ? 1 : 0, idx = e - hs * 640, rel = idx - 63, c = (rel > 256 ? 256 : rel) + 256;
@@ -342,70 +345,85 @@
         if (MODE == 1 && tid < 128) cumv = J.cum[(size_t)(tid >> 6) * J.cum_hs + kt * 64 + (tid & 63)];
         store_tile(J, kt, 0, srow, sch, r0, r1, r2, r3, lds);
         if (MODE == 1 && tid < 128) ((LAS float*)(lds + OFF_CUM))[tid] = cumv;
+        if (nt > 1) { load_tile(J, kt + 1, srow, sch, r0, r1, r2, r3); if (MODE == 1 && tid < 128) cumv = J.cum[(size_t)(tid >> 6) * J.cum_hs + (kt + 1) * 64 + (tid & 63)]; }
     }
     f32x16 o[NDB];
 #pragma unroll
     for (int d = 0; d < NDB; ++d)
 #pragma unroll
         for (int i = 0; i < 16; ++i) o[d][i] = 0.f;
-    float m_run = -INFINITY, l_run = 0.f;
+    float m_ref = 0.f, l_run = 0.f; bool first = true;
     __syncthreads();
     const int b16 = (lane >> 4) & 1, q4 = (lane & 15) >> 2, p4 = lane & 3;
     const int vcol0 = (MODE == 0) ? 0 : 64 * half;
-    for (int it = 0; it < nt; ++it, ++kt) {
+    for (int it = 0; it < nt; ++kt) {
+        {
         const int buf = it & 1; const bool more = it + 1 < nt;
-        float slope2 = 0.f;
         {
-            const Job J = make_job<MODE>(slot);
-            if (more) { load_tile(J, kt + 1, srow, sch, r0, r1, r2, r3); if (MODE == 1 && tid < 128) cumv = J.cum[(size_t)(tid >> 6) * J.cum_hs + (kt + 1) * 64 + (tid & 63)]; }
-            if (MODE == 0) slope2 = J.slope2;
+            if (it + 2 < nt) { load_tile(J, kt + 2, srow, sch, n0, n1, n2, n3); if (MODE == 1 && tid < 128) cumn = J.cum[(size_t)(tid >> 6) * J.cum_hs + (kt + 2) * 64 + (tid & 63)]; }
         }
         const int kc = kc0 + kt;
         const bool vis = active && kc <= qc_w && (MODE != 2 || kc >= qc_w - 8);
         if (vis) {
             const LAS unsigned char* Kb = lds + OFF_K + buf * KT_B + r32 * KP + half * 128 + hi * 16;
+            const int qk = qk0 + 32 * qs + r32 - kt * 64 - 4 * hi;
+            bf16x8 kf[8];
+#pragma unroll
+            for (int d0 = 0; d0 < 4; ++d0) { kf[2 * d0] = *(const LAS bf16x8*)(Kb + d0 * 32); kf[2 * d0 + 1] = *(const LAS bf16x8*)(Kb + 32 * KP + d0 * 32); }
             f32x16 p0, p1;
-#pragma unroll
-            for (int i = 0; i < 16; ++i) { p0[i] = 0.f; p1[i] = 0.f; }
-#pragma unroll
-            for (int d0 = 0; d0 < 4; ++d0) {
-                const bf16x8 kf0 = *(const LAS bf16x8*)(Kb + d0 * 32), kf1 = *(const LAS bf16x8*)(Kb + 32 * KP + d0 * 32);
-                p0 = MFMA32(kf0, qr[d0], p0); p1 = MFMA32(kf1, qr[d0], p1);
-            }
-            const int qk = qk0 + 32 * qs + r32 - kt * 64 - 4 * hi;
             if (MODE == 0) {
-                const float qrel = (float)qk;
-#pragma unroll
-                for (int i = 0; i < 16; ++i) { const float ci = (float)((i & 3) + 8 * (i >> 2));
-                    p0[i] = fmaf(-slope2, fabsf(qrel - ci), p0[i]); p1[i] = fmaf(-slope2, fabsf(qrel - 32.f - ci), p1[i]); }
+                if (kc < qc_w) {
+                    const float base = fmaf(-slope2, (float)qk, -m_ref);
+#pragma unroll
+                    for (int i = 0; i < 16; ++i) { const float ci = (float)((i & 3) + 8 * (i >> 2)); p0[i] = fmaf(slope2, ci, base); p1[i] = fmaf(slope2, ci + 32.f, base); }
+                } else {
+                    const float qrel = (float)qk, nm = -m_ref;
+#pragma unroll
+                    for (int i = 0; i < 16; ++i) { const float ci = (float)((i & 3) + 8 * (i >> 2)); p0[i] = fmaf(-slope2, fabsf(qrel - ci), nm); p1[i] = fmaf(-slope2, fabsf(qrel - 32.f - ci), nm); }
+                }
             } else if (MODE == 1) {
-                const LAS float* ct = (const LAS float*)(lds + OFF_CUM) + buf * 128 + half * 64 + 4 * hi;
+                const LAS float* ct = (const LAS float*)(lds + OFF_CUM) + buf * 128 + half * 64 + 4 * hi; const float nm = -m_ref;
 #pragma unroll
                 for (int g = 0; g < 4; ++g) { const f32x4 c0 = *(const LAS f32x4*)(ct + 8 * g), c1 = *(const LAS f32x4*)(ct + 32 + 8 * g);
 #pragma unroll
-                    for (int e = 0; e < 4; ++e) { p0[4 * g + e] -= c0[e]; p1[4 * g + e] -= c1[e]; } }
-                if (kc == qc_w) {
-#pragma unroll
-                    for (int i = 0; i < 16; ++i) { const int kin = (i & 3) + 8 * (i >> 2) + 4 * hi; if (kin > qin) p0[i] = -INFINITY; if (kin + 32 > qin) p1[i] = -INFINITY; }
-                }
+                    for (int e = 0; e < 4; ++e) { p0[4 * g + e] = nm - c0[e]; p1[4 * g + e] = nm - c1[e]; } }
             } else {
                 const LAS float* tb = (const LAS float*)(lds + OFF_TBL) + half * 640 + (qk + 63 - 59);
 #pragma unroll
-                for (int i = 0; i < 16; ++i) { const int ci = (i & 3) + 8 * (i >> 2); p0[i] += tb[59 - ci]; p1[i] += tb[59 - 32 - ci]; }
-            }
-            float mx = fmaxf(p0[0], p1[0]);
-#pragma unroll
-            for (int i = 1; i < 16; ++i) mx = fmaxf(mx, fmaxf(p0[i], p1[i]));
-            mx = fmaxf(mx, __shfl_xor(mx, 32));
-            const float m_new = fmaxf(m_run, mx), alpha = __builtin_amdgcn_exp2f(m_run - m_new);
-            m_run = m_new; l_run *= alpha;
-#pragma unroll
-            for (int d = 0; d < NDB; ++d)
-#pragma unroll
-                for (int i = 0; i < 16; ++i) o[d][i] *= alpha;
+                for (int i = 0; i < 16; ++i) { const int ci = (i & 3) + 8 * (i >> 2); p0[i] = tb[59 - ci] - m_ref; p1[i] = tb[59 - 32 - ci] - m_ref; }
+            }
+            __builtin_amdgcn_sched_barrier(0);
+#pragma unroll
+            for (int d0 = 0; d0 < 4; ++d0) { p0 = MFMA32(kf[2 * d0], qr[d0], p0); p1 = MFMA32(kf[2 * d0 + 1], qr[d0], p1); }
+            const LAS unsigned char* Vb = lds + OFF_V + buf * VT_B + (4 * hi + q4) * VP + (vcol0 + 16 * b16 + 4 * p4) * 2;
+            s16x4 vr[2][NDB][2];
+#pragma unroll
+            for (int d = 0; d < NDB; ++d) { vr[0][d][0] = vtr(Vb + d * 64); vr[0][d][1] = vtr(Vb + d * 64 + 8 * VP); }
+            __builtin_amdgcn_sched_barrier(0);
+            if (MODE == 1 && kc == qc_w) {
+#pragma unroll
+                for (int i = 0; i < 16; ++i) { const int kin = (i & 3) + 8 * (i >> 2) + 4 * hi; if (kin > qin) p0[i] = -INFINITY; if (kin + 32 > qin) p1[i] = -INFINITY; }
+            }
+            float mx = fmaxf(fmaxf(p0[0], p1[0]), p0[1]);
+#pragma unroll
+            for (int i = 2; i < 16; i += 2) mx = fmaxf(fmaxf(mx, p0[i]), p0[i + 1]);
+#pragma unroll
+            for (int i = 1; i < 16; i += 2) mx = fmaxf(fmaxf(mx, p1[i]), p1[i + 1 < 16 ? i + 1 : i]);
+            { auto rr = __builtin_amdgcn_permlane32_swap(__float_as_uint(mx), __float_as_uint(mx), false, false); mx = fmaxf(__uint_as_float(rr[0]), __uint_as_float(rr[1])); }
+            if (first || __any(mx > 8.f)) {
+                const float dl = first ? mx : fmaxf(mx, 0.f), f = first ? 1.f : __builtin_amdgcn_exp2f(-dl);
+                m_ref += dl; l_run *= f;
+#pragma unroll
+                for (int i = 0; i < 16; ++i) { p0[i] -= dl; p1[i] -= dl; }
+#pragma unroll
+                for (int d = 0; d < NDB; ++d)
+#pragma unroll
+                    for (int i = 0; i < 16; ++i) o[d][i] *= f;
+                first = false;
+            }
             float ls = 0.f;
 #pragma unroll
-            for (int i = 0; i < 16; ++i) { p0[i] = __builtin_amdgcn_exp2f(p0[i] - m_new); p1[i] = __builtin_amdgcn_exp2f(p1[i] - m_new); ls += p0[i] + p1[i]; }
+            for (int i = 0; i < 16; ++i) { p0[i] = __builtin_amdgcn_exp2f(p0[i]); p1[i] = __builtin_amdgcn_exp2f(p1[i]); ls += p0[i] + p1[i]; }
             l_run += ls;
             bf16x8 pf[4];
             { u32x4 t;
@@ -413,24 +431,123 @@
               t.x = pk2(p0[8], p0[9]); t.y = pk2(p0[10], p0[11]); t.z = pk2(p0[12], p0[13]); t.w = pk2(p0[14], p0[15]); pf[1] = __builtin_bit_cast(bf16x8, t);
               t.x = pk2(p1[0], p1[1]); t.y = pk2(p1[2], p1[3]); t.z = pk2(p1[4], p1[5]); t.w = pk2(p1[6], p1[7]); pf[2] = __builtin_bit_cast(bf16x8, t);
               t.x = pk2(p1[8], p1[9]); t.y = pk2(p1[10], p1[11]); t.z = pk2(p1[12], p1[13]); t.w = pk2(p1[14], p1[15]); pf[3] = __builtin_bit_cast(bf16x8, t); }
-            const LAS unsigned char* Vb = lds + OFF_V + buf * VT_B + (4 * hi + q4) * VP + (vcol0 + 16 * b16 + 4 * p4) * 2;
 #pragma unroll
             for (int ks = 0; ks < 4; ++ks) {
+                if (ks < 3) {
+#pragma unroll
+                    for (int d = 0; d < NDB; ++d) { const LAS unsigned char* a = Vb + (16 * (ks + 1)) * VP + d * 64; vr[(ks + 1) & 1][d][0] = vtr(a); vr[(ks + 1) & 1][d][1] = vtr(a + 8 * VP); }
+                }
+                __builtin_amdgcn_sched_barrier(0);
 #pragma unroll
                 for (int d = 0; d < NDB; ++d) {
-                    const LAS unsigned char* a = Vb + (16 * ks) * VP + d * 64;
-                    const s16x4 lo = vtr(a), hv = vtr(a + 8 * VP);
-                    const bf16x8 vf = __builtin_shufflevector(lo, hv, 0, 1, 2, 3, 4, 5, 6, 7);
+                    const bf16x8 vf = __builtin_shufflevector(vr[ks & 1][d][0], vr[ks & 1][d][1], 0, 1, 2, 3, 4, 5, 6, 7);
                     o[d] = MFMA32(vf, pf[ks], o[d]);
                 }
                 __builtin_amdgcn_sched_barrier(0);
             }
         }
         if (more) {
-            const Job J = make_job<MODE>(slot);
             store_tile(J, kt + 1, buf ^ 1, srow, sch, r0, r1, r2, r3, lds); if (MODE == 1 && tid < 128) ((LAS float*)(lds + OFF_CUM))[(buf ^ 1) * 128 + tid] = cumv;
         }
         __syncthreads();
+        }
+        ++it; ++kt;
+        if (it >= nt) break;
+        {
+        const int buf = it & 1; const bool more = it + 1 < nt;
+        {
+            if (it + 2 < nt) { load_tile(J, kt + 2, srow, sch, r0, r1, r2, r3); if (MODE == 1 && tid < 128) cumv = J.cum[(size_t)(tid >> 6) * J.cum_hs + (kt + 2) * 64 + (tid & 63)]; }
+        }
+        const int kc = kc0 + kt;
+        const bool vis = active && kc <= qc_w && (MODE != 2 || kc >= qc_w - 8);
+        if (vis) {
+            const LAS unsigned char* Kb = lds + OFF_K + buf * KT_B + r32 * KP + half * 128 + hi * 16;
+            const int qk = qk0 + 32 * qs + r32 - kt * 64 - 4 * hi;
+            bf16x8 kf[8];
+#pragma unroll
+            for (int d0 = 0; d0 < 4; ++d0) { kf[2 * d0] = *(const LAS bf16x8*)(Kb + d0 * 32); kf[2 * d0 + 1] = *(const LAS bf16x8*)(Kb + 32 * KP + d0 * 32); }
+            f32x16 p0, p1;
+            if (MODE == 0) {
+                if (kc < qc_w) {
+                    const float base = fmaf(-slope2, (float)qk, -m_ref);
+#pragma unroll
+                    for (int i = 0; i < 16; ++i) { const float ci = (float)((i & 3) + 8 * (i >> 2)); p0[i] = fmaf(slope2, ci, base); p1[i] = fmaf(slope2, ci + 32.f, base); }
+                } else {
+                    const float qrel = (float)qk, nm = -m_ref;
+#pragma unroll
+                    for (int i = 0; i < 16; ++i) { const float ci = (float)((i & 3) + 8 * (i >> 2)); p0[i] = fmaf(-slope2, fabsf(qrel - ci), nm); p1[i] = fmaf(-slope2, fabsf(qrel - 32.f - ci), nm); }
+                }
+            } else if (MODE == 1) {
+                const LAS float* ct = (const LAS float*)(lds + OFF_CUM) + buf * 128 + half * 64 + 4 * hi; const float nm = -m_ref;
+#pragma unroll
+                for (int g = 0; g < 4; ++g) { const f32x4 c0 = *(const LAS f32x4*)(ct + 8 * g), c1 = *(const LAS f32x4*)(ct + 32 + 8 * g);
+#pragma unroll
+                    for (int e = 0; e < 4; ++e) { p0[4 * g + e] = nm - c0[e]; p1[4 * g + e] = nm - c1[e]; } }
+            } else {
+                const LAS float* tb = (const LAS float*)(lds + OFF_TBL) + half * 640 + (qk + 63 - 59);
+#pragma unroll
+                for (int i = 0; i < 16; ++i) { const int ci = (i & 3) + 8 * (i >> 2); p0[i] = tb[59 - ci] - m_ref; p1[i] = tb[59 - 32 - ci] - m_ref; }
+            }
+            __builtin_amdgcn_sched_barrier(0);
+#pragma unroll
+            for (int d0 = 0; d0 < 4; ++d0) { p0 = MFMA32(kf[2 * d0], qr[d0], p0); p1 = MFMA32(kf[2 * d0 + 1], qr[d0], p1); }
+            const LAS unsigned char* Vb = lds + OFF_V + buf * VT_B + (4 * hi + q4) * VP + (vcol0 + 16 * b16 + 4 * p4) * 2;
+            s16x4 vr[2][NDB][2];
+#pragma unroll
+            for (int d = 0; d < NDB; ++d) { vr[0][d][0] = vtr(Vb + d * 64); vr[0][d][1] = vtr(Vb + d * 64 + 8 * VP); }
+            __builtin_amdgcn_sched_barrier(0);
+            if (MODE == 1 && kc == qc_w) {
+#pragma unroll
+                for (int i = 0; i < 16; ++i) { const int kin = (i & 3) + 8 * (i >> 2) + 4 * hi; if (kin > qin) p0[i] = -INFINITY; if (kin + 32 > qin) p1[i] = -INFINITY; }
+            }
+            float mx = fmaxf(fmaxf(p0[0], p1[0]), p0[1]);
+#pragma unroll
+            for (int i = 2; i < 16; i += 2) mx = fmaxf(fmaxf(mx, p0[i]), p0[i + 1]);
+#pragma unroll
+            for (int i = 1; i < 16; i += 2) mx = fmaxf(fmaxf(mx, p1[i]), p1[i + 1 < 16 ? i + 1 : i]);
+            { auto rr = __builtin_amdgcn_permlane32_swap(__float_as_uint(mx), __float_as_uint(mx), false, false); mx = fmaxf(__uint_as_float(rr[0]), __uint_as_float(rr[1])); }
+            if (first || __any(mx > 8.f)) {
+                const float dl = first ? mx : fmaxf(mx, 0.f), f = first ? 1.f : __builtin_amdgcn_exp2f(-dl);
+                m_ref += dl; l_run *= f;
+#pragma unroll
+                for (int i = 0; i < 16; ++i) { p0[i] -= dl; p1[i] -= dl; }
+#pragma unroll
+                for (int d = 0; d < NDB; ++d)
+#pragma unroll
+                    for (int i = 0; i < 16; ++i) o[d][i] *= f;
+                first = false;
+            }
+            float ls = 0.f;
+#pragma unroll
+            for (int i = 0; i < 16; ++i) { p0[i] = __builtin_amdgcn_exp2f(p0[i]); p1[i] = __builtin_amdgcn_exp2f(p1[i]); ls += p0[i] + p1[i]; }
+            l_run += ls;
+            bf16x8 pf[4];
+            { u32x4 t;
+              t.x = pk2(p0[0], p0[1]); t.y = pk2(p0[2], p0[3]); t.z = pk2(p0[4], p0[5]); t.w = pk2(p0[6], p0[7]); pf[0] = __builtin_bit_cast(bf16x8, t);
+              t.x = pk2(p0[8], p0[9]); t.y = pk2(p0[10], p0[11]); t.z = pk2(p0[12], p0[13]); t.w = pk2(p0[14], p0[15]); pf[1] = __builtin_bit_cast(bf16x8, t);
+              t.x = pk2(p1[0], p1[1]); t.y = pk2(p1[2], p1[3]); t.z = pk2(p1[4], p1[5]); t.w = pk2(p1[6], p1[7]); pf[2] = __builtin_bit_cast(bf16x8, t);
+              t.x = pk2(p1[8], p1[9]); t.y = pk2(p1[10], p1[11]); t.z = pk2(p1[12], p1[13]); t.w = pk2(p1[14], p1[15]); pf[3] = __builtin_bit_cast(bf16x8, t); }
+#pragma unroll
+            for (int ks = 0; ks < 4; ++ks) {
+                if (ks < 3) {
+#pragma unroll
+                    for (int d = 0; d < NDB; ++d) { const LAS unsigned char* a = Vb + (16 * (ks + 1)) * VP + d * 64; vr[(ks + 1) & 1][d][0] = vtr(a); vr[(ks + 1) & 1][d][1] = vtr(a + 8 * VP); }
+                }
+                __builtin_amdgcn_sched_barrier(0);
+#pragma unroll
+                for (int d = 0; d < NDB; ++d) {
+                    const bf16x8 vf = __builtin_shufflevector(vr[ks & 1][d][0], vr[ks & 1][d][1], 0, 1, 2, 3, 4, 5, 6, 7);
+                    o[d] = MFMA32(vf, pf[ks], o[d]);
+                }
+                __builtin_amdgcn_sched_barrier(0);
+            }
+        }
+        if (more) {
+            store_tile(J, kt + 1, buf ^ 1, srow, sch, n0, n1, n2, n3, lds); if (MODE == 1 && tid < 128) ((LAS float*)(lds + OFF_CUM))[(buf ^ 1) * 128 + tid] = cumn;
+        }
+        __syncthreads();
+        }
+        ++it;
     }
     const float l_tot = l_run + __shfl_xor(l_run, 32);
     const float inv = active ? 1.f / l_tot : 0.f;
@@ -504,8 +621,8 @@
             if (r < I_IN) { transpose_item(a->in[I_WINO], 3072, 1024, 96, (bf16_t*)(ws + WS_WINO), scr, r, lane); continue; } r -= I_IN;
             if (r < I_O) { transpose_item(a->in[I_WOUTE], 1024, 1024, 32, (bf16_t*)(ws + WS_WOUTE), scr, r, lane); continue; } r -= I_O;
             if (r < I_O) { transpose_item(a->in[I_WOUTO], 1024, 1024, 32, (bf16_t*)(ws + WS_WOUTO), scr, r, lane); continue; } r -= I_O;
-            if (r < 2 * I_UP) { const int l = r / I_UP; transpose_item(a->in[I_WUP] + (size_t)l * 1024 * 4096, 4096, 1024, 128, (bf16_t*)(ws + WS_WUP + l * 8 * MiB), scr, r - l * I_UP, lane); continue; } r -= 2 * I_UP;
-            { const int l = r / I_DN; transpose_item(a->in[I_WDN] + (size_t)l * 4096 * 1024, 1024, 4096, 32, (bf16_t*)(ws + WS_WDN + l * 8 * MiB), scr, r - l * I_DN, lane); }
+            if (r < 2 * I_UP) { const int l = r / I_UP; transpose_item(a->in[I_WUP] + (size_t)l * 1024 * 4096, 4096, 1024, 128, (bf16_t*)(ws + (l ? WS_WUP1 : WS_WUP0)), scr, r - l * I_UP, lane); continue; } r -= 2 * I_UP;
+            { const int l = r / I_DN; transpose_item(a->in[I_WDN] + (size_t)l * 4096 * 1024, 1024, 4096, 32, (bf16_t*)(ws + (l ? WS_WDN1 : WS_WDN0)), scr, r - l * I_DN, lane); }
         }
     }
     {
@@ -561,27 +678,81 @@
     for (int i = 0; i < n; ++i) { const int idx = i0 + i; run += (smp && idx >= 1024) ? src1[(size_t)(idx - 1024) * 8] : src0[(size_t)idx * 8]; dst[idx] = run * LOG2E; }
 }
 
-DI void rows_phase(ArgsP a, const float* gpost, const float* gnext, int lane, int wave) {
-    const bf16_t* Y = (const bf16_t*)(a->ws + WS_Y); bf16_t* xn = (bf16_t*)(a->ws + WS_XN);
+constexpr int RW = 3;
+DI void rows_phase(ArgsP a, const float* gpost, const float* gnext, const float* part, int nparts, int lane, int wave, float scl = 1.f) {
+    const bf16_t* Y = (const bf16_t*)(a->ws + WS_Y); bf16_t* xn = (bf16_t*)(a->ws + WS_XN); float* X = a->out;
     const int gw = launder((int)blockIdx.x) * NWAVES + wave, NGW = launder((int)gridDim.x) * NWAVES;
-    for (int m = gw; m < MT; m += NGW) {
-        f32x4 y[4], x[4]; float ss = 0.f;
-#pragma unroll
-        for (int j = 0; j < 4; ++j) { const u32x2 w = ((const u32x2*)(Y + (size_t)m * DM))[lane + 64 * j];
-            y[j].x = __uint_as_float(w.x << 16); y[j].y = __uint_as_float(w.x & 0xffff0000u); y[j].z = __uint_as_float(w.y << 16); y[j].w = __uint_as_float(w.y & 0xffff0000u);
-            ss += (y[j].x * y[j].x + y[j].y * y[j].y) + (y[j].z * y[j].z + y[j].w * y[j].w);
-            x[j] = ((const f32x4*)(a->out + (size_t)m * DM))[lane + 64 * j]; }
-        const float rstd = rsqrtf(wave_sum(ss) * (1.f / DM) + EPS);
-        float s2 = 0.f;
-#pragma unroll
-        for (int j = 0; j < 4; ++j) { const f32x4 g = ((const f32x4*)gpost)[lane + 64 * j]; x[j] = x[j] + y[j] * rstd * g;
-            ((f32x4*)(a->out + (size_t)m * DM))[lane + 64 * j] = x[j]; s2 += (x[j].x * x[j].x + x[j].y * x[j].y) + (x[j].z * x[j].z + x[j].w * x[j].w); }
-        if (gnext) {
-            const float r2 = rsqrtf(wave_sum(s2) * (1.f / DM) + EPS);
-#pragma unroll
-            for (int j = 0; j < 4; ++j) { const f32x4 g = ((const f32x4*)gnext)[lane + 64 * j]; const f32x4 h = x[j] * r2 * g;
-                u32x2 w; w.x = pk2(h.x, h.y); w.y = pk2(h.z, h.w); ((u32x2*)(xn + (size_t)m * DM))[lane + 64 * j] = w; }
-        }
+    f32x4 gp[4], gn[4];
+#pragma unroll
+    for (int j = 0; j < 4; ++j) { gp[j] = ((const f32x4*)gpost)[lane + 64 * j]; gn[j] = gnext ? ((const f32x4*)gnext)[lane + 64 * j] : (f32x4){0.f, 0.f, 0.f, 0.f}; }
+    for (int m0 = gw; m0 < MT; m0 += RW * NGW) {
+        f32x4 y[RW][4], x[RW][4];
+#pragma unroll
+        for (int r = 0; r < RW; ++r) {
+            const int m = m0 + r * NGW;
+            if (m < MT) {
+#pragma unroll
+                for (int j = 0; j < 4; ++j) {
+                    if (m < MP) { const u32x2 w = ((const u32x2*)(Y + (size_t)m * DM))[lane + 64 * j];
+                        y[r][j].x = __uint_as_float(w.x << 16); y[r][j].y = __uint_as_float(w.x & 0xffff0000u); y[r][j].z = __uint_as_float(w.y << 16); y[r][j].w = __uint_as_float(w.y & 0xffff0000u); }
+                    else { y[r][j] = ((const f32x4*)(part + (size_t)(m - MP) * DM))[lane + 64 * j];
+                        for (int p = 1; p < nparts; ++p) y[r][j] = y[r][j] + ((const f32x4*)(part + ((size_t)p * MS + (m - MP)) * DM))[lane + 64 * j]; }
+                    x[r][j] = ((const f32x4*)(X + (size_t)m * DM))[lane + 64 * j];
+                }
+            }
+        }
+#pragma unroll
+        for (int r = 0; r < RW; ++r) {
+            const int m = m0 + r * NGW;
+            if (m < MT) {
+                float ss = 0.f;
+#pragma unroll
+                for (int j = 0; j < 4; ++j) ss += (y[r][j].x * y[r][j].x + y[r][j].y * y[r][j].y) + (y[r][j].z * y[r][j].z + y[r][j].w * y[r][j].w);
+                const float rstd = rsqrtf(wave_sum(ss) * (1.f / DM) + EPS);
+                float s2 = 0.f;
+#pragma unroll
+                for (int j = 0; j < 4; ++j) { x[r][j] = x[r][j] + y[r][j] * (rstd * scl) * gp[j];
+                    ((f32x4*)(X + (size_t)m * DM))[lane + 64 * j] = x[r][j]; s2 += (x[r][j].x * x[r][j].x + x[r][j].y * x[r][j].y) + (x[r][j].z * x[r][j].z + x[r][j].w * x[r][j].w); }
+                if (gnext) {
+                    const float r2 = rsqrtf(wave_sum(s2) * (1.f / DM) + EPS);
+#pragma unroll
+                    for (int j = 0; j < 4; ++j) { const f32x4 h = x[r][j] * r2 * gn[j];
+                        u32x2 w; w.x = pk2(h.x, h.y); w.y = pk2(h.z, h.w); ((u32x2*)(xn + (size_t)m * DM))[lane + 64 * j] = w; }
+                }
+            }
+        }
+    }
+}
+
+DI void sgemm_sample(const bf16_t* A, int K, const bf16_t* Wt, float* P, int gw, int NGW, int lane) {
+    const int r32 = lane & 31, hi = lane >> 5, nks = K >> 9, nunits = 16 * 16 * nks;
+    for (int u = gw; u < nunits; u += NGW) {
+        const int ks = u % nks, t = u / nks, cb = t & 15, rb = t >> 4;
+        const bf16_t* ap = A + (size_t)(rb * 32 + r32) * K + ks * 512 + 8 * hi;
+        const bf16_t* bp0 = Wt + (size_t)(cb * 64 + r32) * K + ks * 512 + 8 * hi; const bf16_t* bp1 = bp0 + (size_t)32 * K;
+        f32x16 c0, c1;
+#pragma unroll
+        for (int i = 0; i < 16; ++i) { c0[i] = 0.f; c1[i] = 0.f; }
+        bf16x8 a[4], b0[4], b1[4];
+#pragma unroll
+        for (int j = 0; j < 4; ++j) { a[j] = *(const bf16x8*)(ap + 16 * j); b0[j] = *(const bf16x8*)(bp0 + 16 * j); b1[j] = *(const bf16x8*)(bp1 + 16 * j); }
+#pragma unroll
+        for (int g = 0; g < 8; ++g) {
+            bf16x8 na[4], nb0[4], nb1[4];
+            if (g < 7) {
+#pragma unroll
+                for (int j = 0; j < 4; ++j) { na[j] = *(const bf16x8*)(ap + 64 * (g + 1) + 16 * j); nb0[j] = *(const bf16x8*)(bp0 + 64 * (g + 1) + 16 * j); nb1[j] = *(const bf16x8*)(bp1 + 64 * (g + 1) + 16 * j); }
+            }
+#pragma unroll
+            for (int j = 0; j < 4; ++j) { c0 = __builtin_amdgcn_mfma_f32_32x32x16_bf16(a[j], b0[j], c0, 0, 0, 0); c1 = __builtin_amdgcn_mfma_f32_32x32x16_bf16(a[j], b1[j], c1, 0, 0, 0); }
+            if (g < 7) {
+#pragma unroll
+                for (int j = 0; j < 4; ++j) { a[j] = na[j]; b0[j] = nb0[j]; b1[j] = nb1[j]; }
+            }
+        }
+        float* pp = P + ((size_t)ks * MS + rb * 32 + 4 * hi) * DM + cb * 64 + r32;
+#pragma unroll
+        for (int i = 0; i < 16; ++i) { const int row = (i & 3) + 8 * (i >> 2); pp[(size_t)row * DM] = c0[i]; pp[(size_t)row * DM + 32] = c1[i]; }
     }
 }
 
@@ -686,14 +857,18 @@
         (void)xcd_barrier_post((unsigned*)a0->ws, (volatile LAS unsigned*)(lds + 131072 + 32));
     }
 #define IN(k) (PH_LO <= (k) && (k) < PH_HI)
+#ifndef T_DUP
+#define T_DUP (-1)
+#endif
+#define REPS(k) for (int rep_ = 0; rep_ < ((k) == T_DUP ? 2 : 1); ++rep_)
 #define SEAM(k) do { if (IN(k) && IN((k) + 1)) { if ((k) == PH_LO) grid.sync(); else { ArgsP ab = fresh_args(); XcdBarrier bb; bb.bar = (unsigned*)ab->ws; bb.x = xb_xcc_id(); bb.st = (volatile LAS unsigned*)(lds + 131072 + 32); xcd_barrier(bb); } } } while (0)
 #define PHASE_ARGS int tid = threadIdx.x; asm volatile("" : "+v"(tid)); const int lane = tid & 63, wave = __builtin_amdgcn_readfirstlane(tid >> 6); (void)lane; (void)wave; ArgsP a = fresh_args(); unsigned char* ws = a->ws; (void)ws; const int bx_ = launder((int)blockIdx.x), G_ = launder((int)gridDim.x); (void)bx_; (void)G_
-    if (IN(0)) { PHASE_ARGS; prologue_phase(lds, a, tid, lane, wave); __syncthreads(); }
+    if (IN(0)) REPS(0) { PHASE_ARGS; prologue_phase(lds, a, tid, lane, wave); __syncthreads(); }
     SEAM(0);
 #pragma unroll
     for (int l = 0; l < 2; ++l) {
         const int p = l * 7;
-        if (IN(p + 1)) {
+        if (IN(p + 1)) REPS(p + 1) {
             PHASE_ARGS;
             if (l == 0) {
                 if (bx_ >= 64 && bx_ < 76) scan_seq(a, (bx_ - 64) * 8 + wave, lane);
@@ -709,7 +884,7 @@
             }
         }
         SEAM(p + 1);
-        if (IN(p + 2)) {
+        if (IN(p + 2)) REPS(p + 2) {
 #ifndef T_NO_EVEN
             if (l == 0) attn_even_phase(lds);
 #endif
@@ -718,30 +893,34 @@
 #endif
             __syncthreads(); }
         SEAM(p + 2);
-        if (IN(p + 3)) {
+        if (IN(p + 3)) REPS(p + 3) {
             PHASE_ARGS;
-            pg8::Gemm g{(const bf16_t*)(ws + WS_ATT), (const bf16_t*)(ws + (l == 0 ? WS_WOUTE : WS_WOUTO)), MT, DM, DM}; pg8::StaticOrder S; S.init(MT, DM, G_, bx_);
+            sgemm_sample((const bf16_t*)(ws + WS_ATT) + (size_t)MP * DM, DM, (const bf16_t*)(ws + (l == 0 ? WS_WOUTE : WS_WOUTO)), (float*)(ws + WS_PART_OUT), bx_ * NWAVES + wave, G_ * NWAVES, lane);
+            __syncthreads();
+            pg8::Gemm g{(const bf16_t*)(ws + WS_ATT), (const bf16_t*)(ws + (l == 0 ? WS_WOUTE : WS_WOUTO)), MP, DM, DM}; pg8::StaticOrder S; S.init(MP, DM, G_, bx_);
             EpiX<0> E{(bf16_t*)(ws + WS_Y), DM, nullptr};
             pg8::gemm_phase<EpiX<0>, pg8::StaticOrder, true, true>(lds, g, S, E);
         }
         SEAM(p + 3);
-        if (IN(p + 4)) { PHASE_ARGS; rows_phase(a, a->in[I_GQM] + l * DM, a->in[I_GPF] + l * DM, lane, wave); }
+        if (IN(p + 4)) REPS(p + 4) { PHASE_ARGS; rows_phase(a, a->in[I_GQM] + l * DM, a->in[I_GPF] + l * DM, (const float*)(ws + WS_PART_OUT), 2, lane, wave, rep_ == 0 ? 1.f : 0.f); }
         SEAM(p + 4);
-        if (IN(p + 5)) {
+        if (IN(p + 5)) REPS(p + 5) {
             PHASE_ARGS;
-            pg8::Gemm g{(const bf16_t*)(ws + WS_XN), (const bf16_t*)(ws + WS_WUP + l * 8 * MiB), MT, FF, DM}; pg8::StaticOrder S; S.init(MT, FF, G_, bx_);
+            pg8::Gemm g{(const bf16_t*)(ws + WS_XN), (const bf16_t*)(ws + (l ? WS_WUP1 : WS_WUP0)), MT, FF, DM}; pg8::StaticOrder S; S.init(MT, FF, G_, bx_);
             EpiX<1> E{(bf16_t*)(ws + WS_H), FF, nullptr};
             pg8::gemm_phase<EpiX<1>, pg8::StaticOrder, true, true>(lds, g, S, E);
         }
         SEAM(p + 5);
-        if (IN(p + 6)) {
+        if (IN(p + 6)) REPS(p + 6) {
             PHASE_ARGS;
-            pg8::Gemm g{(const bf16_t*)(ws + WS_H), (const bf16_t*)(ws + WS_WDN + l * 8 * MiB), MT, DM, FF}; pg8::StaticOrder S; S.init(MT, DM, G_, bx_);
+            sgemm_sample((const bf16_t*)(ws + WS_H) + (size_t)MP * FF, FF, (const bf16_t*)(ws + (l ? WS_WDN1 : WS_WDN0)), (float*)(ws + WS_PART_DN), bx_ * NWAVES + wave, G_ * NWAVES, lane);
+            __syncthreads();
+            pg8::Gemm g{(const bf16_t*)(ws + WS_H), (const bf16_t*)(ws + (l ? WS_WDN1 : WS_WDN0)), MP, DM, FF}; pg8::StaticOrder S; S.init(MP, DM, G_, bx_);
             EpiX<0> E{(bf16_t*)(ws + WS_Y), DM, nullptr};
             pg8::gemm_phase<EpiX<0>, pg8::StaticOrder, true, true>(lds, g, S, E);
         }
         SEAM(p + 6);
-        if (IN(p + 7)) { PHASE_ARGS; rows_phase(a, a->in[I_GQF] + l * DM, l == 0 ? a->in[I_GPM] + DM : nullptr, lane, wave); }
+        if (IN(p + 7)) REPS(p + 7) { PHASE_ARGS; rows_phase(a, a->in[I_GQF] + l * DM, l == 0 ? a->in[I_GPM] + DM : nullptr, (const float*)(ws + WS_PART_DN), 8, lane, wave); }
         SEAM(p + 7);
     }
 #undef IN
```
